# Kernel optimization log

Hardware: AMD Instinct MI355X
Metric: run time of the kernel (lower is better)

The kernel has to match this reference:

```python
"""One layer of a hybrid decoder trunk with parallel head groups (Hymba-style).

Inputs:
  x          (BATCH, SEQ, D_MODEL)   residual stream
  w_in       (DEPTH, D_MODEL, D_IN_PROJ) single combined input projection
  w_out      (DEPTH, D_MIX, D_MODEL)  single output projection
  norm_pre   (DEPTH, D_MODEL)         sandwich pre-norm gain
  norm_post  (DEPTH, D_MODEL)         sandwich post-norm gain
  gn_sb      (DEPTH, SB_WIDTH)        output RMSNorm gain, stick-breaking group
  gn_sw      (DEPTH, SW_WIDTH)        output RMSNorm gain, sliding-window group
  sinks      (DEPTH, SW_HEADS)        learned attention-sink logits
  rel_bias   (N_BUCKETS, SW_HEADS)    T5 relative-position bias, shared by all layers
Output: (BATCH, SEQ, D_MODEL)
"""
import math
import jax, jax.numpy as jnp
from jax import lax

D_MODEL = 2048
BATCH = 1
SEQ = 16384
DEPTH = 1

HEAD_DIM = 64
D_MIX = D_MODEL
SB_HEADS = 16
SW_HEADS = 16
SW_KV_HEADS = 4
SB_WIDTH = SB_HEADS * HEAD_DIM
SW_WIDTH = SW_HEADS * HEAD_DIM
SW_KV_WIDTH = SW_KV_HEADS * HEAD_DIM
WINDOW = 128
BLOCK = 128
N_BUCKETS = 32
MAX_DISTANCE = 128
RMS_EPS = 1e-6
SPLIT_POINTS = (
    SB_WIDTH,
    2 * SB_WIDTH,
    3 * SB_WIDTH,
    4 * SB_WIDTH,
    4 * SB_WIDTH + SW_WIDTH,
    4 * SB_WIDTH + SW_WIDTH + SW_KV_WIDTH,
    4 * SB_WIDTH + SW_WIDTH + 2 * SW_KV_WIDTH,
)
D_IN_PROJ = 4 * SB_WIDTH + 2 * SW_WIDTH + 2 * SW_KV_WIDTH


def rmsnorm(x, g):
    xf = x.astype(jnp.float32)
    y = xf * lax.rsqrt(jnp.mean(xf * xf, axis=-1, keepdims=True) + RMS_EPS)
    return (y * g.astype(jnp.float32)).astype(x.dtype)


def t5_bucket(dist):
    """Causal T5 bucketing of distance t - s (>= 0): 16 exact buckets, 16 log-spaced up to MAX_DISTANCE."""
    n = jnp.maximum(dist, 0)
    max_exact = N_BUCKETS // 2
    nf = jnp.maximum(n, 1).astype(jnp.float32)
    large = max_exact + (jnp.log(nf / max_exact) / math.log(MAX_DISTANCE / max_exact)
                         * (N_BUCKETS - max_exact)).astype(jnp.int32)
    large = jnp.minimum(large, N_BUCKETS - 1)
    return jnp.where(n < max_exact, n, large)


def stick_breaking_attention(q, k, v):
    """q,k,v: (B, S, SB_WIDTH). A[t,s] = beta_ts * prod_{s<j<t}(1-beta_tj), beta = sigmoid(q.k/sqrt(d)), s < t."""
    b, s = q.shape[:2]
    nb = s // BLOCK
    scale = HEAD_DIM ** -0.5
    qh = q.reshape(b, nb, BLOCK, SB_HEADS, HEAD_DIM).transpose(1, 0, 2, 3, 4)
    kh = k.reshape(b, s, SB_HEADS, HEAD_DIM)
    vh = v.reshape(b, s, SB_HEADS, HEAD_DIM).astype(jnp.float32)
    key_pos = jnp.arange(s)

    def one_block(args):
        q_blk, blk = args
        z = jnp.einsum('bqhd,bshd->bhqs', q_blk, kh).astype(jnp.float32) * scale
        q_pos = blk * BLOCK + jnp.arange(BLOCK)
        before = key_pos[None, :] < q_pos[:, None]
        log_1m_beta = jnp.where(before, jax.nn.log_sigmoid(-z), 0.0)
        suffix = lax.cumsum(log_1m_beta, axis=3, reverse=True) - log_1m_beta
        w = jnp.where(before, jnp.exp(jax.nn.log_sigmoid(z) + suffix), 0.0)
        return jnp.einsum('bhqs,bshd->bqhd', w, vh)

    out = lax.map(one_block, (qh, jnp.arange(nb)))
    return out.transpose(1, 0, 2, 3, 4).reshape(b, s, SB_WIDTH).astype(q.dtype)


def sliding_window_gqa(q, k, v, sinks, rel_bias):
    """q: (B,S,SW_WIDTH), k,v: (B,S,SW_KV_WIDTH). Window: 0 <= t-s < WINDOW, per-head sink logit, T5 bias."""
    b, s = q.shape[:2]
    nb = s // BLOCK
    grp = SW_HEADS // SW_KV_HEADS
    scale = HEAD_DIM ** -0.5
    qb = q.reshape(b, nb, BLOCK, SW_KV_HEADS, grp, HEAD_DIM)
    kh = k.reshape(b, s, SW_KV_HEADS, HEAD_DIM)
    vh = v.reshape(b, s, SW_KV_HEADS, HEAD_DIM)
    pad = ((0, 0), (BLOCK, 0), (0, 0), (0, 0))
    kp = jnp.pad(kh, pad)
    vp = jnp.pad(vh, pad)
    kb = jnp.concatenate([kp[:, :s].reshape(b, nb, BLOCK, SW_KV_HEADS, HEAD_DIM),
                          kh.reshape(b, nb, BLOCK, SW_KV_HEADS, HEAD_DIM)], axis=2)
    vb = jnp.concatenate([vp[:, :s].reshape(b, nb, BLOCK, SW_KV_HEADS, HEAD_DIM),
                          vh.reshape(b, nb, BLOCK, SW_KV_HEADS, HEAD_DIM)], axis=2)
    logits = jnp.einsum('bnqhgd,bnchd->bnhgqc', qb, kb).astype(jnp.float32) * scale

    qi = jnp.arange(BLOCK)[:, None]
    ci = jnp.arange(2 * BLOCK)[None, :]
    dist = qi + BLOCK - ci
    bias = rel_bias.astype(jnp.float32)[t5_bucket(dist)]
    bias = bias.transpose(2, 0, 1).reshape(SW_KV_HEADS, grp, BLOCK, 2 * BLOCK)
    in_window = (dist >= 0) & (dist < WINDOW)
    key_pos = jnp.arange(nb)[:, None] * BLOCK - BLOCK + ci
    valid = in_window[None] & (key_pos >= 0)[:, None, :]
    logits = jnp.where(valid[None, :, None, None], logits + bias, -jnp.inf)

    sink = sinks.astype(jnp.float32).reshape(SW_KV_HEADS, grp)[None, None, :, :, None, None]
    m = jnp.maximum(jnp.max(logits, axis=-1, keepdims=True), sink)
    p = jnp.exp(logits - m)
    denom = jnp.sum(p, axis=-1, keepdims=True) + jnp.exp(sink - m)
    out = jnp.einsum('bnhgqc,bnchd->bnqhgd', p / denom, vb.astype(jnp.float32))
    return out.reshape(b, s, SW_WIDTH).astype(q.dtype)


def setup_inputs(seed: int = 0) -> dict:
    key = jax.random.key(seed)
    ks = jax.random.split(key, 9)
    x = jax.random.normal(ks[0], (BATCH, SEQ, D_MODEL), jnp.float32)
    w_in = jax.random.normal(ks[1], (DEPTH, D_MODEL, D_IN_PROJ), jnp.float32) * D_MODEL ** -0.5
    w_out = jax.random.normal(ks[2], (DEPTH, D_MIX, D_MODEL), jnp.float32) * D_MIX ** -0.5
    norm_pre = 1.0 + 0.02 * jax.random.normal(ks[3], (DEPTH, D_MODEL), jnp.float32)
    norm_post = 1.0 + 0.02 * jax.random.normal(ks[4], (DEPTH, D_MODEL), jnp.float32)
    gn_sb = 1.0 + 0.02 * jax.random.normal(ks[5], (DEPTH, SB_WIDTH), jnp.float32)
    gn_sw = 1.0 + 0.02 * jax.random.normal(ks[6], (DEPTH, SW_WIDTH), jnp.float32)
    sinks = 0.5 * jax.random.normal(ks[7], (DEPTH, SW_HEADS), jnp.float32)
    rel_bias = 0.1 * jax.random.normal(ks[8], (N_BUCKETS, SW_HEADS), jnp.float32)
    return {"x": x, "w_in": w_in, "w_out": w_out, "norm_pre": norm_pre, "norm_post": norm_post,
            "gn_sb": gn_sb, "gn_sw": gn_sw, "sinks": sinks, "rel_bias": rel_bias}


def reference(x, w_in, w_out, norm_pre, norm_post, gn_sb, gn_sw, sinks, rel_bias):
    h = x
    for l in range(DEPTH):
        u = rmsnorm(h, norm_pre[l])
        proj = jnp.einsum('bsd,de->bse', u, w_in[l])
        q_sb, k_sb, v_sb, z_sb, q_sw, k_sw, v_sw, z_sw = jnp.split(proj, SPLIT_POINTS, axis=-1)
        o_sb = stick_breaking_attention(q_sb, k_sb, v_sb)
        o_sw = sliding_window_gqa(q_sw, k_sw, v_sw, sinks[l], rel_bias)
        o_sb = rmsnorm(o_sb, gn_sb[l]) * jax.nn.silu(z_sb)
        o_sw = rmsnorm(o_sw, gn_sw[l]) * jax.nn.silu(z_sw)
        y = jnp.einsum('bse,ed->bsd', jnp.concatenate([o_sb, o_sw], axis=-1), w_out[l])
        h = h + rmsnorm(y, norm_post[l])
    return h
```

## Files before the change

### kernel.hip

```cpp
#include <hip/hip_runtime.h>
#include <cstdio>
#include <cstdint>

#ifndef MK_N_LAUNCHES
#define MK_N_LAUNCHES 1
#endif

namespace pg8 {
#define PG8_LAS __attribute__((address_space(3)))
typedef unsigned short bf16_t;
typedef short bf16x8 __attribute__((ext_vector_type(8)));
typedef float f32x4 __attribute__((ext_vector_type(4)));
typedef unsigned u32x4 __attribute__((ext_vector_type(4)));
constexpr int BM = 256, BK = 64, HALF = 128, HTB = HALF * BK * 2  , STAGE_BYTES = 8 * HTB, NXCD = 8, WGM = 8;

__host__ __device__ __forceinline__ int lds_byte(int r, int c) { const int st = (r >> 4) * 2 + (c >> 5), rr = r & 15, cc = c & 31, ob = rr * 64 + cc * 2; return st * 1024 + (ob ^ (((ob >> 9) & 1) << 5)); }
__host__ __device__ __forceinline__ void stage_rc(int b, int& R, int& C) { const int st = b / 1024, sb = b % 1024, swz = sb ^ (((sb >> 9) & 1) << 5); R = (st >> 1) * 16 + swz / 64; C = (st & 1) * 32 + (swz % 64) / 2; }
__host__ __device__ __forceinline__ int perm32(int rho) { const int n = rho >> 4, i = rho & 15; return 8 * (i >> 2) + 4 * n + (i & 3); }

struct Unit { int pm, pn; };
struct Gemm { const bf16_t* A; const bf16_t* Bt; int M, N, K; };

struct StaticOrder {
    int nM, nN, nwg, G, c;
    __host__ __device__ void init(int M, int N, int G_, int c_) { nM = M / BM; nN = N / BM; nwg = nM * nN; G = G_; c = c_; }
    __host__ __device__ bool next(int i, Unit& u) const {
        const long L = (long)i * G + c; if (L >= nwg) return false;
        int wgid = (int)L; { const int q = nwg / NXCD, r = nwg % NXCD, xcd = wgid % NXCD, off = wgid / NXCD; wgid = (xcd < r ? xcd * (q + 1) : r * (q + 1) + (xcd - r) * q) + off; }
        const int nig = WGM * nN, gid = wgid / nig, fm = gid * WGM, gsz = (nM - fm) < WGM ? (nM - fm) : WGM;
        u.pm = fm + ((wgid % nig) % gsz); u.pn = (wgid % nig) / gsz; return true;
    }
    __device__ __forceinline__ void a_ready(const Unit&) const {}
    __device__ __forceinline__ void done(const Unit&) const {}
};

__device__ __forceinline__ unsigned cvt_pk_bf16(float lo, float hi) { unsigned r; asm volatile("v_cvt_pk_bf16_f32 %0, %1, %2" : "=v"(r) : "v"(lo), "v"(hi)); return r; }

struct EpiProj {
    static constexpr bool PERM = true, AFTER_DRAIN = false, MID = false;
    bf16_t* O; int ldc; float qscale;
    __device__ __forceinline__ void mid(f32x4 (&)[2][2][4][2], int, int, int) const {}
    __device__ __forceinline__ void operator()(const f32x4 (&acc)[2][2][4][2], const Unit& u, int wr, int wc, int fr, int fq, int) const {
        const int row0 = u.pm * BM + wr * 64 + fr; const int colt = u.pn * BM;
        const float sc = (u.pn < 4 || (u.pn >= 16 && u.pn < 20)) ? qscale : 1.f;
        const int col0 = colt + wc * 32 + 8 * fq;
#pragma unroll
        for (int ai = 0; ai < 2; ++ai)
#pragma unroll
            for (int m = 0; m < 4; ++m) { bf16_t* rowp = O + (size_t)(row0 + ai * HALF + m * 16) * ldc + col0;
#pragma unroll
                for (int bj = 0; bj < 2; ++bj) { const f32x4 v0 = acc[ai][bj][m][0] * sc, v1 = acc[ai][bj][m][1] * sc;
                    u32x4 w; w.x = cvt_pk_bf16(v0[0], v0[1]); w.y = cvt_pk_bf16(v0[2], v0[3]); w.z = cvt_pk_bf16(v1[0], v1[1]); w.w = cvt_pk_bf16(v1[2], v1[3]);
                    *(u32x4*)(rowp + bj * HALF) = w; } }
    }
};
struct EpiY {
    static constexpr bool PERM = true, AFTER_DRAIN = false, MID = true;
    typedef float f32x2v __attribute__((ext_vector_type(2)));
    bf16_t* Y; int ldc; float* ssq; const PG8_LAS f32x2v* tab;
    __device__ __forceinline__ void mid(f32x4 (&acc)[2][2][4][2], int ui, int wr, int fr) const {
#pragma unroll
        for (int ai = 0; ai < 2; ++ai)
#pragma unroll
            for (int m = 0; m < 4; ++m) { const float r = tab[ui * BM + ai * HALF + wr * 64 + m * 16 + fr].x;
#pragma unroll
                for (int bj = 0; bj < 2; ++bj)
#pragma unroll
                    for (int n = 0; n < 2; ++n) acc[ai][bj][m][n] = acc[ai][bj][m][n] * r; }
    }
    __device__ __forceinline__ void operator()(const f32x4 (&acc)[2][2][4][2], const Unit& u, int wr, int wc, int fr, int fq, int ui) const {
        const int row0 = u.pm * BM + wr * 64 + fr; const int col0 = u.pn * BM + wc * 32 + 8 * fq;
#pragma unroll
        for (int ai = 0; ai < 2; ++ai)
#pragma unroll
            for (int m = 0; m < 4; ++m) { const int row = row0 + ai * HALF + m * 16; const float f = tab[ui * BM + ai * HALF + wr * 64 + m * 16 + fr].y;
                bf16_t* rowp = Y + (size_t)row * ldc + col0; float s = 0.f;
#pragma unroll
                for (int bj = 0; bj < 2; ++bj) { const f32x4 v0 = acc[ai][bj][m][0] * f, v1 = acc[ai][bj][m][1] * f;
                    s += (v0[0] * v0[0] + v0[1] * v0[1]) + (v0[2] * v0[2] + v0[3] * v0[3]) + (v1[0] * v1[0] + v1[1] * v1[1]) + (v1[2] * v1[2] + v1[3] * v1[3]);
                    u32x4 w; w.x = cvt_pk_bf16(v0[0], v0[1]); w.y = cvt_pk_bf16(v0[2], v0[3]); w.z = cvt_pk_bf16(v1[0], v1[1]); w.w = cvt_pk_bf16(v1[2], v1[3]);
                    *(u32x4*)(rowp + bj * HALF) = w; }
                s += __shfl_xor(s, 16); s += __shfl_xor(s, 32);
                if (fq == 0) ssq[(size_t)row * 32 + u.pn * 4 + wc] = s; }
    }
};

template <class Epi, class Sched, bool ALIGN_EPI = false, bool SP2 = false>
__device__ __forceinline__ void gemm_phase(PG8_LAS unsigned char* lds, const Gemm g, const Sched& S, const Epi& E) {
    const int tid = threadIdx.x, wid = __builtin_amdgcn_readfirstlane(tid >> 6), lane = tid & 63, wr = wid >> 2, wc = wid & 3, fr = lane & 15, fq = lane >> 4;
    const int K = g.K, nt = K / BK;
    unsigned voffA[2], voffB[2];
#pragma unroll
    for (int i = 0; i < 2; ++i) { int R, C; stage_rc(tid * 16 + i * 8192, R, C); const int Rb = Epi::PERM ? ((R & ~31) + perm32(R & 31)) : R;
        voffA[i] = (unsigned)(R * K + C) * 2u; voffB[i] = (unsigned)(Rb * K + C) * 2u; }
    const size_t kstep = (size_t)(BK * 2);
    const size_t hstep = (size_t)HALF * K * 2;
    const size_t tstep = 2 * hstep;
    const unsigned ldsw = (unsigned)wid * 1024u;
    const int aoff = lds_byte(wr * 64 + fr, fq * 8), boff = lds_byte(wc * 32 + fr, fq * 8);
#define PG8_SA(b, h) (((b) * 2 + (h)) * HTB)
#define PG8_SB(b, h) ((4 + (b) * 2 + (h)) * HTB)
#define PG8_STAGE(bufoff, gbase, voff) do { _Pragma("unroll") for (int _i = 0; _i < 2; ++_i) \
        __builtin_amdgcn_global_load_lds((const unsigned*)((const char*)(gbase) + (voff)[_i]), (PG8_LAS unsigned*)(lds + (bufoff) + ldsw + _i * 8192), 16, 0, 0); } while (0)
#define PG8_LDA(dst, b, h) do { _Pragma("unroll") for (int m = 0; m < 4; ++m) _Pragma("unroll") for (int k = 0; k < 2; ++k) dst[m][k] = *(const PG8_LAS bf16x8*)(lds + PG8_SA(b, h) + aoff + m * 2048 + k * 1024); } while (0)
#define PG8_LDB(dst, b, h) do { _Pragma("unroll") for (int n = 0; n < 2; ++n) _Pragma("unroll") for (int k = 0; k < 2; ++k) dst[n][k] = *(const PG8_LAS bf16x8*)(lds + PG8_SB(b, h) + boff + n * 2048 + k * 1024); } while (0)
#define PG8_MMA(ai, bj, At, Bt) do { __builtin_amdgcn_s_setprio(1); _Pragma("unroll") for (int m = 0; m < 4; ++m) _Pragma("unroll") for (int n = 0; n < 2; ++n) _Pragma("unroll") for (int k = 0; k < 2; ++k) \
        acc[ai][bj][m][n] = __builtin_amdgcn_mfma_f32_16x16x32_bf16(Bt[n][k], At[m][k], acc[ai][bj][m][n], 0, 0, 0); __builtin_amdgcn_s_setprio(0); } while (0)
#define PG8_WAIT_V(n) asm volatile("s_waitcnt vmcnt(" #n ")" ::: "memory")
#define PG8_WAIT_L(n) asm volatile("s_waitcnt lgkmcnt(" #n ")" ::: "memory")
#define PG8_BAR __builtin_amdgcn_s_barrier()
#define PG8_SCHED __builtin_amdgcn_sched_barrier(0)
    Unit cur, nxt; int ui = 0;
    if (!S.next(0, cur)) return;
    f32x4 acc[2][2][4][2];
#pragma unroll
    for (int a = 0; a < 2; ++a)
#pragma unroll
        for (int b = 0; b < 2; ++b)
#pragma unroll
            for (int m = 0; m < 4; ++m)
#pragma unroll
                for (int n = 0; n < 2; ++n) acc[a][b][m][n] = (f32x4){0.f, 0.f, 0.f, 0.f};
    bf16x8 At[4][2], B0[2][2], B1[2][2];
    const char* cA = (const char*)g.A + (size_t)cur.pm * tstep; const char* cB = (const char*)g.Bt + (size_t)cur.pn * tstep;
    S.a_ready(cur);
    if constexpr (SP2) {
        PG8_STAGE(PG8_SB(0, 0), cB, voffB); PG8_STAGE(PG8_SB(0, 1), cB + hstep, voffB); PG8_STAGE(PG8_SA(0, 0), cA, voffA); PG8_STAGE(PG8_SA(0, 1), cA + hstep, voffA);
        if (wr == 1) PG8_BAR;
        PG8_WAIT_V(2); PG8_BAR;
        PG8_STAGE(PG8_SB(1, 0), cB + kstep, voffB); PG8_STAGE(PG8_SA(1, 0), cA + kstep, voffA); PG8_STAGE(PG8_SB(1, 1), cB + hstep + kstep, voffB);
        PG8_WAIT_V(6); PG8_BAR;
    } else {
        PG8_STAGE(PG8_SB(0, 0), cB, voffB); PG8_STAGE(PG8_SA(0, 0), cA, voffA); PG8_STAGE(PG8_SB(0, 1), cB + hstep, voffB); PG8_STAGE(PG8_SA(0, 1), cA + hstep, voffA);
        if (wr == 1) PG8_BAR;
        PG8_WAIT_V(4); PG8_BAR;
        PG8_STAGE(PG8_SB(1, 0), cB + kstep, voffB); PG8_STAGE(PG8_SA(1, 0), cA + kstep, voffA); PG8_STAGE(PG8_SB(1, 1), cB + hstep + kstep, voffB);
        PG8_WAIT_V(6); PG8_BAR;
    }
    for (;;) {
        const bool has_next = S.next(ui + 1, nxt);
        const char* nA = has_next ? (const char*)g.A + (size_t)nxt.pm * tstep : cA; const char* nB = has_next ? (const char*)g.Bt + (size_t)nxt.pn * tstep : cB;
        for (int t = 0; t < nt; t += 2) {
            const bool last = (t == nt - 2);
            const char* a1 = cA + (size_t)(t + 1) * kstep;
            const char* a2 = last ? nA : cA + (size_t)(t + 2) * kstep; const char* b2 = last ? nB : cB + (size_t)(t + 2) * kstep;
            const char* a3 = a2 + kstep; const char* b3 = b2 + kstep;
            if (last && has_next) S.a_ready(nxt);
            if constexpr (Epi::MID) { if (t == nt / 2) { E.mid(acc, ui, wr, fr); PG8_SCHED; } }
            if constexpr (SP2) {
            PG8_LDB(B0, 0, 0); PG8_LDB(B1, 0, 1); PG8_SCHED; PG8_LDA(At, 0, 0); PG8_STAGE(PG8_SA(1, 1), a1 + hstep, voffA);
            PG8_WAIT_V(8); PG8_WAIT_L(0); PG8_BAR; PG8_MMA(0, 0, At, B0); PG8_MMA(0, 1, At, B1); PG8_BAR; PG8_SCHED;
            PG8_LDA(At, 0, 1); PG8_STAGE(PG8_SB(0, 0), b2, voffB); PG8_STAGE(PG8_SB(0, 1), b2 + hstep, voffB); PG8_STAGE(PG8_SA(0, 0), a2, voffA);
            PG8_WAIT_V(8); PG8_WAIT_L(0); PG8_BAR; PG8_MMA(1, 0, At, B0); PG8_MMA(1, 1, At, B1); PG8_BAR; PG8_SCHED;
            PG8_LDB(B0, 1, 0); PG8_LDB(B1, 1, 1); PG8_SCHED; PG8_LDA(At, 1, 0); PG8_STAGE(PG8_SA(0, 1), a2 + hstep, voffA);
            PG8_WAIT_V(8); PG8_WAIT_L(0); PG8_BAR; PG8_MMA(0, 0, At, B0); PG8_MMA(0, 1, At, B1); PG8_BAR; PG8_SCHED;
            PG8_LDA(At, 1, 1); PG8_STAGE(PG8_SB(1, 0), b3, voffB); PG8_STAGE(PG8_SB(1, 1), b3 + hstep, voffB); PG8_STAGE(PG8_SA(1, 0), a3, voffA);
            PG8_WAIT_V(8); PG8_WAIT_L(0); PG8_BAR; PG8_MMA(1, 0, At, B0); PG8_MMA(1, 1, At, B1); PG8_BAR; PG8_SCHED;
            } else {
            PG8_LDB(B0, 0, 0); PG8_SCHED; PG8_LDA(At, 0, 0); PG8_STAGE(PG8_SA(1, 1), a1 + hstep, voffA);
            PG8_WAIT_L(8); PG8_BAR; PG8_WAIT_L(0); PG8_MMA(0, 0, At, B0); PG8_BAR; PG8_SCHED;
            PG8_LDB(B1, 0, 1); PG8_STAGE(PG8_SB(0, 0), b2, voffB);
            PG8_BAR; PG8_WAIT_L(0); PG8_MMA(0, 1, At, B1); PG8_BAR;
            PG8_LDA(At, 0, 1); PG8_STAGE(PG8_SA(0, 0), a2, voffA);
            PG8_BAR; PG8_WAIT_L(0); PG8_MMA(1, 0, At, B0); PG8_BAR; PG8_SCHED;
            PG8_STAGE(PG8_SB(0, 1), b2 + hstep, voffB);
            PG8_WAIT_V(6); PG8_BAR; PG8_MMA(1, 1, At, B1); PG8_BAR;
            PG8_LDB(B0, 1, 0); PG8_SCHED; PG8_LDA(At, 1, 0); PG8_STAGE(PG8_SA(0, 1), a2 + hstep, voffA);
            PG8_WAIT_L(8); PG8_BAR; PG8_WAIT_L(0); PG8_MMA(0, 0, At, B0); PG8_BAR; PG8_SCHED;
            PG8_LDB(B1, 1, 1); PG8_STAGE(PG8_SB(1, 0), b3, voffB);
            PG8_BAR; PG8_WAIT_L(0); PG8_MMA(0, 1, At, B1); PG8_BAR;
            PG8_LDA(At, 1, 1); PG8_STAGE(PG8_SA(1, 0), a3, voffA);
            PG8_BAR; PG8_WAIT_L(0); PG8_MMA(1, 0, At, B0); PG8_BAR; PG8_SCHED;
            PG8_STAGE(PG8_SB(1, 1), b3 + hstep, voffB);
            PG8_WAIT_V(6); PG8_BAR; PG8_MMA(1, 1, At, B1); PG8_BAR;
            }
        }
        if constexpr (ALIGN_EPI) { if (wr == 0) PG8_BAR; }
        if constexpr (!Epi::AFTER_DRAIN) { E(acc, cur, wr, wc, fr, fq, ui); S.done(cur); }
        if (!has_next) break;
#pragma unroll
        for (int a = 0; a < 2; ++a)
#pragma unroll
            for (int b = 0; b < 2; ++b)
#pragma unroll
                for (int m = 0; m < 4; ++m)
#pragma unroll
                    for (int n = 0; n < 2; ++n) acc[a][b][m][n] = (f32x4){0.f, 0.f, 0.f, 0.f};
        cur = nxt; cA = nA; cB = nB; ++ui;
        if constexpr (ALIGN_EPI) { if (wr == 1) PG8_BAR; }
    }
    PG8_WAIT_V(0);
    if constexpr (!ALIGN_EPI) { if (wr == 0) PG8_BAR; }
    PG8_BAR;
#undef PG8_SA
#undef PG8_SB
#undef PG8_STAGE
#undef PG8_LDA
#undef PG8_LDB
#undef PG8_MMA
#undef PG8_WAIT_V
#undef PG8_WAIT_L
#undef PG8_BAR
#undef PG8_SCHED
}
}

constexpr int NWAVES = 8;
constexpr int N_LAUNCHES = MK_N_LAUNCHES;
constexpr int PER_PHASE = 5;
constexpr int M = 16384, DM = 2048, NP = 6656, HD = 64;
constexpr int C_QSB = 0, C_KSB = 1024, C_VSB = 2048, C_ZSB = 3072, C_QSW = 4096, C_KSW = 5120, C_VSW = 5376, C_ZSW = 5632;
constexpr float RMS_EPS = 1e-6f;
constexpr float LOG2E = 1.4426950408889634f;
constexpr float QSCALE = 0.125f * LOG2E;

constexpr size_t MiB = 1u << 20;
constexpr size_t WS_CTL = 0, CTL_ZERO_BYTES = 1 * MiB;
constexpr size_t WS_WIN = 2 * MiB;
constexpr size_t WS_WOUT = 28 * MiB;
constexpr size_t WS_SSQ1 = 36 * MiB;
constexpr size_t WS_SSQ2 = 38 * MiB;
constexpr size_t WS_XN = 40 * MiB;
constexpr size_t WS_A2 = 104 * MiB;
constexpr size_t WS_PROJ = 168 * MiB;
constexpr size_t WS_Y = 376 * MiB;
constexpr size_t WS_END = 440 * MiB;
constexpr int CW_TMO = 0, CW_CODE = 1;
constexpr int CW_BAR = 4096;

constexpr int RING_OFF = 0, RING_BYTES = 131072;
constexpr int LDSCTL_OFF = RING_BYTES, MISC_OFF = LDSCTL_OFF + 320;
constexpr int TAB_OFF = RING_BYTES + 1024;
constexpr int LDS_BYTES = 147456;
static_assert(TAB_OFF + 4096 <= LDS_BYTES && MISC_OFF + 128 <= TAB_OFF, "LDS map");

#define GAS __attribute__((address_space(1)))
#define LAS __attribute__((address_space(3)))
typedef unsigned short bf16;
typedef unsigned v4u __attribute__((ext_vector_type(4)));
typedef unsigned v2u __attribute__((ext_vector_type(2)));
typedef float f32x4 __attribute__((ext_vector_type(4)));
typedef float f32x2 __attribute__((ext_vector_type(2)));
typedef float f32x16 __attribute__((ext_vector_type(16)));
typedef short bf16x8 __attribute__((ext_vector_type(8)));
typedef short s16x4 __attribute__((ext_vector_type(4)));
typedef GAS unsigned gu32;
#define RLX_AGENT __ATOMIC_RELAXED, __HIP_MEMORY_SCOPE_AGENT
#define LDS_WAIT() asm volatile("s_waitcnt lgkmcnt(0)" ::: "memory")
#define VM_WAIT() asm volatile("s_waitcnt vmcnt(0)" ::: "memory")
__device__ __forceinline__ unsigned f2bf(float f) { unsigned u = __builtin_bit_cast(unsigned, f); return (u + 0x7fffu + ((u >> 16) & 1u)) >> 16; }
__device__ __forceinline__ unsigned pk2(float lo, float hi) { return f2bf(lo) | (f2bf(hi) << 16); }
__device__ __forceinline__ float bf_lo(unsigned w) { return __builtin_bit_cast(float, w << 16); }
__device__ __forceinline__ float bf_hi(unsigned w) { return __builtin_bit_cast(float, w & 0xffff0000u); }

#define XB_TMO      128
#define XB_XCNT(j)  (256  + 64 * (j))
#define XB_XSUB(j)  (1280 + 64 * (j))
#define XB_XGEN(j)  (2304 + 64 * (j))
#define XB_TOP      3328
#define XB_TOPGEN   3392
#define XCD_BAR_WORDS 3456
#define XB_SPIN_CAP (1u << 18)
__device__ __forceinline__ unsigned xb_ld(unsigned* p)              { return __hip_atomic_load(p, __ATOMIC_RELAXED, __HIP_MEMORY_SCOPE_AGENT); }
__device__ __forceinline__ unsigned xb_add(unsigned* p, unsigned v) { return __hip_atomic_fetch_add(p, v, __ATOMIC_RELAXED, __HIP_MEMORY_SCOPE_AGENT); }
__device__ __forceinline__ unsigned xb_xcc_id() { return (unsigned)__builtin_amdgcn_s_getreg((3 << 11) | 20) & 0xFu; }
#define XB_SPIN(cond, bar) do { unsigned _sp = 0; while (cond) { __builtin_amdgcn_s_sleep(1); \
    if ((++_sp & 255u) == 0u) { if (xb_ld(&(bar)[XB_TMO])) break; if (_sp > XB_SPIN_CAP) { atomicAdd(&(bar)[XB_TMO], 1u); break; } } } } while (0)
struct XcdBarrier { unsigned* bar; unsigned x; volatile LAS unsigned* st; };
__device__ __forceinline__ XcdBarrier xcd_barrier_post(unsigned* bar, volatile LAS unsigned* st) {
    XcdBarrier b; b.bar = bar; b.x = xb_xcc_id(); b.st = st;
    if (threadIdx.x == 0) (void)xb_add(&bar[XB_XCNT(b.x)], 1u);
    return b;
}
__device__ __forceinline__ void xcd_barrier_complete(unsigned* bar, unsigned x, unsigned& nloc, unsigned& nx) {
    const unsigned G = gridDim.x * gridDim.y * gridDim.z;
    unsigned sum, cnt, mine, sp = 0u;
    for (;;) {
        sum = 0u; cnt = 0u; mine = 0u;
#pragma unroll
        for (unsigned j = 0; j < 16; ++j) { const unsigned c = xb_ld(&bar[XB_XCNT(j)]); sum += c; cnt += (c > 0u) ? 1u : 0u; mine = (j == x) ? c : mine; }
        if (sum == G) break;
        __builtin_amdgcn_s_sleep(1);
        if ((++sp & 255u) == 0u) { if (xb_ld(&bar[XB_TMO])) break; if (sp > XB_SPIN_CAP) { atomicAdd(&bar[XB_TMO], 1u); break; } }
    }
    nloc = mine > 0u ? mine : 1u; nx = cnt > 0u ? cnt : 1u;
}
__device__ __forceinline__ void xcd_barrier(const XcdBarrier& b) {
    asm volatile("s_waitcnt vmcnt(0)" ::: "memory");
    __syncthreads();
    if (threadIdx.x == 0) {
        unsigned* bar = b.bar;
        __builtin_amdgcn_s_waitcnt(0);
        unsigned nloc = b.st[0], nx = b.st[1];
        if (nloc == 0u) { xcd_barrier_complete(bar, b.x, nloc, nx); b.st[0] = nloc; b.st[1] = nx; }
        const unsigned old = xb_add(&bar[XB_XSUB(b.x)], 1u);
        const unsigned gen = old / nloc;
        if (old + 1u == (gen + 1u) * nloc) {
            __builtin_amdgcn_fence(__ATOMIC_RELEASE, "agent");
            asm volatile("s_waitcnt vmcnt(0)" ::: "memory");
            const unsigned og = xb_add(&bar[XB_TOP], 1u);
            const unsigned tg = og / nx;
            if (og + 1u == (tg + 1u) * nx) xb_add(&bar[XB_TOPGEN], 1u);
            else XB_SPIN(xb_ld(&bar[XB_TOPGEN]) == tg, bar);
            __builtin_amdgcn_fence(__ATOMIC_ACQUIRE, "agent");
            xb_add(&bar[XB_XGEN(b.x)], 1u);
            asm volatile("s_waitcnt vmcnt(0)" ::: "memory");
        } else {
            XB_SPIN(xb_ld(&bar[XB_XGEN(b.x)]) == gen, bar);
            __builtin_amdgcn_fence(__ATOMIC_ACQUIRE, "agent");
            asm volatile("s_waitcnt vmcnt(0)" ::: "memory");
        }
    }
    __syncthreads();
}

struct Frame {
    LAS unsigned char* lds;
    volatile LAS unsigned* MISC;
    gu32* ctl;
    int tid, lane, wave;
    int vcu, G;
    const float *x, *w_in, *w_out, *g_pre, *g_post, *gn_sb, *gn_sw, *sinks, *rel_bias; float* out;
    bf16 *WinT, *WoutT, *XN, *A2, *PROJ, *Y; float *SSQ1, *SSQ2;
};

__device__ __forceinline__ float wave_sum(float v) {
#pragma unroll
    for (int o = 1; o < 64; o <<= 1) v += __shfl_xor(v, o);
    return v;
}
__device__ __forceinline__ void p0_transpose_item(const float* W, int K, int N, bf16* WT, LAS float* scr, int item, int lane) {
    const int nblk = N / 32, kb = item / nblk, nb = item % nblk, k0 = 64 * kb, n0 = 32 * nb;
#pragma unroll 8
    for (int i = 0; i < 32; ++i) { const int kk = 2 * i + (lane >> 5); scr[kk * 33 + (lane & 31)] = W[(size_t)(k0 + kk) * N + n0 + (lane & 31)]; }
    LDS_WAIT(); asm volatile("" ::: "memory");
    const int c = lane & 7;
#pragma unroll
    for (int j = 0; j < 4; ++j) { const int n = (lane >> 3) + 8 * j; const LAS float* s = scr + (8 * c) * 33 + n;
        v4u o; o.x = pk2(s[0 * 33], s[1 * 33]); o.y = pk2(s[2 * 33], s[3 * 33]); o.z = pk2(s[4 * 33], s[5 * 33]); o.w = pk2(s[6 * 33], s[7 * 33]);
        *(GAS v4u*)(WT + (size_t)(n0 + n) * K + k0 + 8 * c) = o; }
    LDS_WAIT(); asm volatile("" ::: "memory");
}
__device__ __forceinline__ void rms_row_to_bf16(int lane, const float* xrow, const float* g, bf16* orow) {
    const GAS f32x4* xr = (const GAS f32x4*)xrow + lane; const GAS f32x4* gr = (const GAS f32x4*)g + lane;
    f32x4 v[8]; float s = 0.f;
#pragma unroll
    for (int j = 0; j < 8; ++j) { v[j] = xr[64 * j]; s += (v[j].x * v[j].x + v[j].y * v[j].y) + (v[j].z * v[j].z + v[j].w * v[j].w); }
    const float rstd = 1.f / sqrtf(wave_sum(s) * (1.f / DM) + RMS_EPS);
    GAS v2u* o8 = (GAS v2u*)orow + lane;
#pragma unroll
    for (int j = 0; j < 8; ++j) { const f32x4 gg = gr[64 * j]; v2u o; o.x = pk2(v[j].x * rstd * gg.x, v[j].y * rstd * gg.y); o.y = pk2(v[j].z * rstd * gg.z, v[j].w * rstd * gg.w); o8[64 * j] = o; }
}
__device__ __forceinline__ void p0_prologue(Frame& F) {
    LAS float* scr = (LAS float*)(F.lds + RING_OFF + F.wave * 16384);
    const int gw = F.vcu * NWAVES + F.wave, NGW = F.G * NWAVES;
    constexpr int I_IN = (DM / 64) * (NP / 32), I_OUT = (DM / 64) * (DM / 32);
    for (int it = gw; it < I_IN + I_OUT; it += NGW) {
        if (it < I_IN) p0_transpose_item(F.w_in, DM, NP, F.WinT, scr, it, F.lane);
        else p0_transpose_item(F.w_out, DM, DM, F.WoutT, scr, it - I_IN, F.lane);
    }
    for (int m = gw; m < M; m += NGW) rms_row_to_bf16(F.lane, F.x + (size_t)m * DM, F.g_pre, F.XN + (size_t)m * DM);
}
__device__ __forceinline__ void p4_final(Frame& F) {
    const int gw = F.vcu * NWAVES + F.wave, NGW = F.G * NWAVES;
    for (int m = gw; m < M; m += NGW) {
        float s = (F.lane < 32) ? *(const GAS float*)(F.SSQ2 + (size_t)m * 32 + F.lane) : 0.f;
        const float rs = 1.f / sqrtf(wave_sum(s) * (1.f / DM) + RMS_EPS);
        const GAS f32x4* xr = (const GAS f32x4*)(F.x + (size_t)m * DM) + F.lane; const GAS f32x4* gr = (const GAS f32x4*)F.g_post + F.lane;
        const GAS v2u* yr = (const GAS v2u*)(F.Y + (size_t)m * DM) + F.lane; GAS f32x4* orow = (GAS f32x4*)(F.out + (size_t)m * DM) + F.lane;
#pragma unroll
        for (int j = 0; j < 8; ++j) { const f32x4 xv = xr[64 * j], gg = gr[64 * j]; const v2u yv = yr[64 * j];
            f32x4 o; o.x = xv.x + bf_lo(yv.x) * rs * gg.x; o.y = xv.y + bf_hi(yv.x) * rs * gg.y; o.z = xv.z + bf_lo(yv.y) * rs * gg.z; o.w = xv.w + bf_hi(yv.y) * rs * gg.w;
            orow[64 * j] = o; }
    }
}

namespace att {
constexpr int NSLOT = 12, KB = 4096;
constexpr int L_K = 0, L_V = NSLOT * KB, L_TBL = 2 * NSLOT * KB, L_FLG = L_TBL + 1024, L_END = L_FLG + 64;
constexpr int STG_PITCH = 272, STG_WAVE = 32 * STG_PITCH;
static_assert(L_END <= RING_BYTES && 8 * STG_WAVE <= L_TBL, "attention LDS map");
__device__ __forceinline__ int crow(int r, int hi) { return (r & 3) + 8 * (r >> 2) + 4 * hi; }
__device__ __forceinline__ float swap_lo(float v, float& hi_out) {
    auto rr = __builtin_amdgcn_permlane32_swap(__float_as_uint(v), __float_as_uint(v), false, false);
    hi_out = __uint_as_float(rr[1]); return __uint_as_float(rr[0]);
}
typedef short v4i16_t __attribute__((ext_vector_type(4)));
__device__ __forceinline__ s16x4 vtr(const LAS unsigned char* p) { return __builtin_bit_cast(s16x4, __builtin_amdgcn_ds_read_tr16_b64_v4i16((LAS v4i16_t*)p)); }

template <bool SB>
__device__ __forceinline__ void unit(Frame& F, int head, int qt) {
    const int tid = F.tid, lane = F.lane, wid = F.wave, r32 = lane & 31, hh = lane >> 5;
    LAS unsigned char* ring = F.lds + RING_OFF;
    volatile LAS unsigned* flg = (volatile LAS unsigned*)(ring + L_FLG);
    LAS float* tbl = (LAS float*)(ring + L_TBL);
    const int T0 = qt * 8, q0w = qt * 256 + wid * 32;
    const int qcol = SB ? C_QSB + head * HD : C_QSW + head * HD;
    const int kcol = SB ? C_KSB + head * HD : C_KSW + (head >> 2) * HD;
    const int vcol = SB ? C_VSB + head * HD : C_VSW + (head >> 2) * HD;
    const int zcol = SB ? C_ZSB + head * HD : C_ZSW + head * HD;
    const int lrow = (tid >> 3) & 31, lch = tid & 7;
    const bf16* lsrc = F.PROJ + (size_t)lrow * NP + (tid < 256 ? kcol : vcol) + lch * 8;
    const int ldst = (tid < 256 ? L_K : L_V) + lrow * 128 + lch * 16;
    if (tid < 16) flg[tid] = 0u;
    if (!SB) {
        if (tid < 192) { const int dist = 159 - tid; float v = -INFINITY;
            if (dist >= 0 && dist < 128) { int b = dist; if (dist >= 16) { b = 16 + (int)(logf((float)dist * (1.f / 16.f)) / 2.0794415416798357f * 16.f); b = b > 31 ? 31 : b; }
                v = F.rel_bias[b * 16 + head] * LOG2E; }
            tbl[tid] = v; }
    }
    {
        v4u pre[8];
#pragma unroll
        for (int i = 0; i < 8; ++i) pre[i] = *(const GAS v4u*)(lsrc + (size_t)(T0 + i) * 32 * NP);
#pragma unroll
        for (int i = 0; i < 8; ++i) *(LAS v4u*)(ring + ldst + ((T0 + i) % NSLOT) * KB) = pre[i];
    }
    bf16x8 qr[4];
    { const bf16* qp = F.PROJ + (size_t)(q0w + r32) * NP + qcol + hh * 8;
#pragma unroll
      for (int d0 = 0; d0 < 4; ++d0) qr[d0] = *(const GAS bf16x8*)(qp + d0 * 16); }
    f32x16 o0 = {}, o1 = {};
    float carry = 1.f;
    float mrun = SB ? 0.f : F.sinks[head] * LOG2E, lrun = 1.f;
    bool done = false;
    __syncthreads();
    const int kbase = r32 * 128 + hh * 16;
    const int vbase = (4 * hh + ((lane & 15) >> 2)) * 128 + (16 * ((lane >> 4) & 1) + 4 * (lane & 3)) * 2;
    for (int j = 0;; ++j) {
        const int kt = T0 + wid - j;
        const bool act = (kt >= 0) && !done;
        const int xt = T0 - j - 1; const bool pf = xt >= 0;
        v4u pre1 = {};
        if (pf) pre1 = *(const GAS v4u*)(lsrc + (size_t)xt * 32 * NP);
        if (act) {
            const int slot = kt % NSLOT;
            const LAS unsigned char* kp = ring + L_K + slot * KB + kbase;
            const LAS unsigned char* vp = ring + L_V + slot * KB + vbase;
            f32x16 p;
            if (SB) p = (f32x16){};
            else { const LAS float* tb = tbl + (159 - 32 * j - r32 + 4 * hh);
#pragma unroll
                for (int r = 0; r < 16; ++r) p[r] = tb[crow(r, 0)]; }
#pragma unroll
            for (int d0 = 0; d0 < 4; ++d0) { const bf16x8 kf = *(const LAS bf16x8*)(kp + d0 * 32); p = __builtin_amdgcn_mfma_f32_32x32x16_bf16(kf, qr[d0], p, 0, 0, 0); }
            float w[16];
            if (SB) {
                float s[16];
#pragma unroll
                for (int r = 0; r < 16; ++r) { const float zc = fminf(p[r], 100.f); float e = __builtin_amdgcn_exp2f(zc); float u = __builtin_amdgcn_rcpf(1.f + e);
                    if (j == 0) { const bool msk = crow(r, hh) >= r32; e = msk ? 0.f : e; u = msk ? 1.f : u; }
                    w[r] = e; s[r] = u; }
                float r1[4], P[4];
#pragma unroll
                for (int g = 0; g < 4; ++g) { s[4 * g + 2] *= s[4 * g + 3]; s[4 * g + 1] *= s[4 * g + 2]; s[4 * g] *= s[4 * g + 1]; const float r0 = swap_lo(s[4 * g], r1[g]); P[g] = r0 * r1[g]; }
                float A[4]; A[3] = carry; A[2] = A[3] * P[3]; A[1] = A[2] * P[2]; A[0] = A[1] * P[1]; carry = A[0] * P[0];
#pragma unroll
                for (int g = 0; g < 4; ++g) { const float off = hh == 0 ? A[g] * r1[g] : A[g];
#pragma unroll
                    for (int i = 0; i < 4; ++i) w[4 * g + i] = w[4 * g + i] * (s[4 * g + i] * off); }
            } else {
                float rm = p[0];
#pragma unroll
                for (int r = 1; r < 16; ++r) rm = fmaxf(rm, p[r]);
                { float hi; const float lo = swap_lo(rm, hi); rm = fmaxf(lo, hi); }
                const float mn = fmaxf(mrun, rm), alpha = __builtin_amdgcn_exp2f(mrun - mn); mrun = mn;
                float sum = 0.f;
#pragma unroll
                for (int r = 0; r < 16; ++r) { w[r] = __builtin_amdgcn_exp2f(p[r] - mn); sum += w[r]; }
                { float hi; const float lo = swap_lo(sum, hi); sum = lo + hi; }
                lrun = lrun * alpha + sum;
#pragma unroll
                for (int r = 0; r < 16; ++r) { o0[r] *= alpha; o1[r] *= alpha; }
            }
#pragma unroll
            for (int s2 = 0; s2 < 2; ++s2) {
                v4u wp; wp.x = pg8::cvt_pk_bf16(w[8 * s2 + 0], w[8 * s2 + 1]); wp.y = pg8::cvt_pk_bf16(w[8 * s2 + 2], w[8 * s2 + 3]); wp.z = pg8::cvt_pk_bf16(w[8 * s2 + 4], w[8 * s2 + 5]); wp.w = pg8::cvt_pk_bf16(w[8 * s2 + 6], w[8 * s2 + 7]);
                const bf16x8 wf = __builtin_bit_cast(bf16x8, wp);
#pragma unroll
                for (int db = 0; db < 2; ++db) {
                    const s16x4 lo = vtr(vp + (16 * s2) * 128 + db * 64), hi = vtr(vp + (16 * s2 + 8) * 128 + db * 64);
                    const bf16x8 vf = (bf16x8){lo[0], lo[1], lo[2], lo[3], hi[0], hi[1], hi[2], hi[3]};
                    if (db == 0) o0 = __builtin_amdgcn_mfma_f32_32x32x16_bf16(vf, wf, o0, 0, 0, 0); else o1 = __builtin_amdgcn_mfma_f32_32x32x16_bf16(vf, wf, o1, 0, 0, 0);
                }
            }
        }
        if (SB) done = done || (kt <= 0) || __all(carry == 0.f);
        else done = done || (kt <= 0) || (j >= 4);
        if (pf) *(LAS v4u*)(ring + ldst + (xt % NSLOT) * KB) = pre1;
        if (lane == 0) flg[(j & 1) * 8 + wid] = done ? 1u : 0u;
        __syncthreads();
        unsigned alld = 1u;
#pragma unroll
        for (int i = 0; i < 8; ++i) alld &= flg[(j & 1) * 8 + i];
        if (alld) break;
    }
    if (!SB) { const float il = 1.f / lrun;
#pragma unroll
        for (int r = 0; r < 16; ++r) { o0[r] *= il; o1[r] *= il; } }
    { float ss = 0.f;
#pragma unroll
      for (int r = 0; r < 16; ++r) ss += o0[r] * o0[r] + o1[r] * o1[r];
      float hi; const float lo = swap_lo(ss, hi); ss = lo + hi;
      if (hh == 0) F.SSQ1[(size_t)(q0w + r32) * 32 + (SB ? 0 : 16) + head] = ss; }
    LAS unsigned char* stg = ring + wid * STG_WAVE;
#pragma unroll
    for (int g = 0; g < 4; ++g) {
        *(LAS f32x4*)(stg + r32 * STG_PITCH + (8 * g + 4 * hh) * 4) = (f32x4){o0[4 * g], o0[4 * g + 1], o0[4 * g + 2], o0[4 * g + 3]};
        *(LAS f32x4*)(stg + r32 * STG_PITCH + (32 + 8 * g + 4 * hh) * 4) = (f32x4){o1[4 * g], o1[4 * g + 1], o1[4 * g + 2], o1[4 * g + 3]};
    }
    LDS_WAIT(); asm volatile("" ::: "memory");
    const float* gn = SB ? F.gn_sb : F.gn_sw;
#pragma unroll
    for (int k = 0; k < 4; ++k) {
        const int piece = lane + 64 * k, row = piece >> 3, ch = piece & 7;
        const f32x4 a = *(const LAS f32x4*)(stg + row * STG_PITCH + ch * 32), b = *(const LAS f32x4*)(stg + row * STG_PITCH + ch * 32 + 16);
        const v4u zz = *(const GAS v4u*)(F.PROJ + (size_t)(q0w + row) * NP + zcol + ch * 8);
        const f32x4 g0 = *(const GAS f32x4*)(gn + head * HD + ch * 8), g1 = *(const GAS f32x4*)(gn + head * HD + ch * 8 + 4);
        float z[8] = {bf_lo(zz.x), bf_hi(zz.x), bf_lo(zz.y), bf_hi(zz.y), bf_lo(zz.z), bf_hi(zz.z), bf_lo(zz.w), bf_hi(zz.w)};
        float ov[8] = {a.x * g0.x, a.y * g0.y, a.z * g0.z, a.w * g0.w, b.x * g1.x, b.y * g1.y, b.z * g1.z, b.w * g1.w};
#pragma unroll
        for (int i = 0; i < 8; ++i) ov[i] *= z[i] * __builtin_amdgcn_rcpf(1.f + __builtin_amdgcn_exp2f(-z[i] * LOG2E));
        v4u ow; ow.x = pg8::cvt_pk_bf16(ov[0], ov[1]); ow.y = pg8::cvt_pk_bf16(ov[2], ov[3]); ow.z = pg8::cvt_pk_bf16(ov[4], ov[5]); ow.w = pg8::cvt_pk_bf16(ov[6], ov[7]);
        *(GAS v4u*)(F.A2 + (size_t)(q0w + row) * DM + (SB ? 0 : 1024) + head * HD + ch * 8) = ow;
    }
    __syncthreads();
}

__device__ __forceinline__ void phase(Frame& F) {
    for (int u = F.vcu; u < 2048; u += F.G) {
        if (u < 1024) unit<true>(F, u >> 6, u & 63);
        else unit<false>(F, (u - 1024) >> 6, u & 63);
    }
}
}

struct Args { const float* in[9]; float* out; unsigned char* ws; int ph_lo, ph_hi, li, pad; };
__global__ void __launch_bounds__(NWAVES * 64, 2) hymba_fwd(Args args) {
    extern __shared__ __attribute__((aligned(16))) unsigned char lds[];
    Frame F;
    F.lds = (LAS unsigned char*)lds;
    F.MISC = (volatile LAS unsigned*)(F.lds + MISC_OFF);
    F.tid = threadIdx.x; F.lane = F.tid & 63; F.wave = __builtin_amdgcn_readfirstlane(F.tid >> 6);
    F.G = gridDim.x; { const int bx = blockIdx.x; F.vcu = (F.G % 8 == 0) ? (bx % 8) * (F.G / 8) + bx / 8 : bx; }
    unsigned char* ws = args.ws;
    F.ctl = (gu32*)(ws + WS_CTL);
    F.x = args.in[0]; F.w_in = args.in[1]; F.w_out = args.in[2]; F.g_pre = args.in[3]; F.g_post = args.in[4]; F.gn_sb = args.in[5]; F.gn_sw = args.in[6]; F.sinks = args.in[7]; F.rel_bias = args.in[8];
    F.out = args.out;
    F.WinT = (bf16*)(ws + WS_WIN); F.WoutT = (bf16*)(ws + WS_WOUT); F.XN = (bf16*)(ws + WS_XN); F.A2 = (bf16*)(ws + WS_A2); F.PROJ = (bf16*)(ws + WS_PROJ); F.Y = (bf16*)(ws + WS_Y);
    F.SSQ1 = (float*)(ws + WS_SSQ1); F.SSQ2 = (float*)(ws + WS_SSQ2);
    for (int u = F.tid; u < (TAB_OFF - LDSCTL_OFF) / 4; u += NWAVES * 64) ((LAS unsigned*)(F.lds + LDSCTL_OFF))[u] = 0u;
    __syncthreads();
    XcdBarrier bar; bar.bar = (unsigned*)(F.ctl + CW_BAR); bar.x = 0; bar.st = nullptr;
    if (N_LAUNCHES != PER_PHASE) bar = xcd_barrier_post((unsigned*)(F.ctl + CW_BAR), F.MISC + 8);
#define GRID_BAR(seam) do { if (N_LAUNCHES == PER_PHASE) { if (F.tid == 0) __hip_atomic_store(F.ctl + CW_TMO, 0xBADBA0u | (unsigned)(seam), RLX_AGENT); } else { xcd_barrier(bar); } } while (0)
    const int lo = args.ph_lo, hi = args.ph_hi;
#define IN(k) (lo <= (k) && (k) < hi)
#define BOTH(k) (IN(k) && IN((k) + 1))

    if (IN(0)) { p0_prologue(F); if (BOTH(0)) GRID_BAR(0); }

    if (IN(1)) {
        pg8::Gemm g{F.XN, F.WinT, M, NP, DM}; pg8::StaticOrder S; S.init(M, NP, F.G, (int)blockIdx.x);
        pg8::EpiProj E{F.PROJ, NP, QSCALE};
        pg8::gemm_phase<pg8::EpiProj, pg8::StaticOrder, true, true>(F.lds + RING_OFF, g, S, E);
        if (BOTH(1)) GRID_BAR(1);
    }

    if (IN(2)) { att::phase(F); if (BOTH(2)) GRID_BAR(2); }

    if (IN(3)) {
        pg8::StaticOrder S; S.init(M, DM, F.G, (int)blockIdx.x);
        LAS f32x2* tab = (LAS f32x2*)(F.lds + TAB_OFF);
        { const int ui = F.tid >> 8, row = F.tid & 255; pg8::Unit u;
          if (S.next(ui, u)) { const GAS f32x4* sp = (const GAS f32x4*)(F.SSQ1 + (size_t)(u.pm * 256 + row) * 32);
              float a = 0.f, b = 0.f;
#pragma unroll
              for (int i = 0; i < 4; ++i) { const f32x4 v = sp[i], w = sp[4 + i]; a += (v.x + v.y) + (v.z + v.w); b += (w.x + w.y) + (w.z + w.w); }
              const float rsb = 1.f / sqrtf(a * (1.f / 1024.f) + RMS_EPS), rsw = 1.f / sqrtf(b * (1.f / 1024.f) + RMS_EPS);
              tab[ui * 256 + row] = (f32x2){rsb / rsw, rsw}; } }
        __syncthreads();
        pg8::Gemm g{F.A2, F.WoutT, M, DM, DM};
        pg8::EpiY E{F.Y, DM, F.SSQ2, (const LAS pg8::EpiY::f32x2v*)tab};
        pg8::gemm_phase<pg8::EpiY, pg8::StaticOrder, true, true>(F.lds + RING_OFF, g, S, E);
        if (BOTH(3)) GRID_BAR(3);
    }

    if (IN(4)) { p4_final(F); }
#undef IN
#undef BOTH
}

extern "C" void kernel_launch(void* const* d_in, const int* in_sizes, int n_in, void* d_out, int out_size, void* d_ws, size_t ws_size, hipStream_t stream) {
    static int grid = 0;
    if (grid == 0) {
        if (n_in != 9 || in_sizes[0] != M * DM || out_size != M * DM || ws_size < WS_END) { fprintf(stderr, "kernel_launch: unexpected shapes (n_in %d, in0 %d, out %d, ws %zu); nothing launched\n", n_in, n_in > 0 ? in_sizes[0] : -1, out_size, ws_size); grid = -1; return; }
        int dev = 0, cus = 0, per_cu = 0;
        if (hipGetDevice(&dev) != hipSuccess || hipDeviceGetAttribute(&cus, hipDeviceAttributeMultiprocessorCount, dev) != hipSuccess) { fprintf(stderr, "kernel_launch: device query failed\n"); grid = -1; return; }
        if (hipFuncSetAttribute((const void*)hymba_fwd, hipFuncAttributeMaxDynamicSharedMemorySize, LDS_BYTES) != hipSuccess) { fprintf(stderr, "kernel_launch: hipFuncSetAttribute failed\n"); grid = -1; return; }
        if (hipOccupancyMaxActiveBlocksPerMultiprocessor(&per_cu, (const void*)hymba_fwd, NWAVES * 64, LDS_BYTES) != hipSuccess || per_cu < 1) { fprintf(stderr, "kernel_launch: occupancy query reports %d workgroups per CU\n", per_cu); per_cu = 1; }
        (void)hipGetLastError();
        grid = cus;
    }
    if (grid < 0) return;
    if (hipMemsetAsync((char*)d_ws + WS_CTL, 0, CTL_ZERO_BYTES, stream) != hipSuccess) { fprintf(stderr, "kernel_launch: hipMemsetAsync failed\n"); return; }
    Args a{};
    for (int i = 0; i < 9; ++i) a.in[i] = (const float*)d_in[i];
    a.out = (float*)d_out; a.ws = (unsigned char*)d_ws;
    for (int li = 0; li < N_LAUNCHES; ++li) {
        a.ph_lo = (N_LAUNCHES == PER_PHASE) ? li : 0; a.ph_hi = (N_LAUNCHES == PER_PHASE) ? li + 1 : PER_PHASE; a.li = li;
        hipLaunchKernelGGL(hymba_fwd, dim3(grid), dim3(NWAVES * 64), LDS_BYTES, stream, a);
        const hipError_t le = hipPeekAtLastError();
        if (le != hipSuccess) { fprintf(stderr, "kernel_launch: launch %d failed: %s\n", li, hipGetErrorName(le)); break; }
    }
}
```

Baseline: 750.4 us.

## Restructure attention into per-head streaming with split KV/Q/Z buffers and blocked layouts

```diff
diff --git a/kernel.hip b/kernel.hip
--- a/kernel.hip
+++ b/kernel.hip
@@ -2,6 +2,18 @@
 #include <cstdio>
 #include <cstdint>
 
+#ifndef MK_ATT_EXTRA
+#define MK_ATT_EXTRA 0
+#endif
+#ifndef MK_ATT_DUP
+#define MK_ATT_DUP 1
+#endif
+#ifndef MK_ATT_DUPST
+#define MK_ATT_DUPST 1
+#endif
+#ifndef MK_REPEAT
+#define MK_REPEAT -1
+#endif
 #ifndef MK_N_LAUNCHES
 #define MK_N_LAUNCHES 1
 #endif
@@ -37,25 +49,43 @@
 __device__ __forceinline__ unsigned cvt_pk_bf16(float lo, float hi) { unsigned r; asm volatile("v_cvt_pk_bf16_f32 %0, %1, %2" : "=v"(r) : "v"(lo), "v"(hi)); return r; }
 
 struct EpiProj {
-    static constexpr bool PERM = true, AFTER_DRAIN = false, MID = false;
-    bf16_t* O; int ldc; float qscale;
+    static constexpr bool PERM = true, AFTER_DRAIN = false, MID = false, ABLK = false;
+    bf16_t* KV; bf16_t* QB; bf16_t* ZB; float qscale;
     __device__ __forceinline__ void mid(f32x4 (&)[2][2][4][2], int, int, int) const {}
     __device__ __forceinline__ void operator()(const f32x4 (&acc)[2][2][4][2], const Unit& u, int wr, int wc, int fr, int fq, int) const {
-        const int row0 = u.pm * BM + wr * 64 + fr; const int colt = u.pn * BM;
-        const float sc = (u.pn < 4 || (u.pn >= 16 && u.pn < 20)) ? qscale : 1.f;
-        const int col0 = colt + wc * 32 + 8 * fq;
-#pragma unroll
-        for (int ai = 0; ai < 2; ++ai)
-#pragma unroll
-            for (int m = 0; m < 4; ++m) { bf16_t* rowp = O + (size_t)(row0 + ai * HALF + m * 16) * ldc + col0;
-#pragma unroll
-                for (int bj = 0; bj < 2; ++bj) { const f32x4 v0 = acc[ai][bj][m][0] * sc, v1 = acc[ai][bj][m][1] * sc;
-                    u32x4 w; w.x = cvt_pk_bf16(v0[0], v0[1]); w.y = cvt_pk_bf16(v0[2], v0[3]); w.z = cvt_pk_bf16(v1[0], v1[1]); w.w = cvt_pk_bf16(v1[2], v1[3]);
-                    *(u32x4*)(rowp + bj * HALF) = w; } }
+        const int pn = u.pn, row0 = u.pm * BM + wr * 64 + fr;
+        const bool isq = pn < 4 || (pn >= 16 && pn < 20), gate = (pn >= 12 && pn < 16) || pn >= 22;
+        const float sc = isq ? qscale : 1.f;
+        if (isq || gate) {
+            bf16_t* base = isq ? QB : ZB;
+            const int colt = (pn < 16 ? (pn & 3) * BM : 1024 + ((pn - (isq ? 16 : 22)) * BM)) + wc * 32 + 8 * fq;
+#pragma unroll
+            for (int ai = 0; ai < 2; ++ai)
+#pragma unroll
+                for (int m = 0; m < 4; ++m) { const int row = row0 + ai * HALF + m * 16;
+#pragma unroll
+                    for (int bj = 0; bj < 2; ++bj) { f32x4 v0 = acc[ai][bj][m][0] * sc, v1 = acc[ai][bj][m][1] * sc;
+                        if (gate) {
+#pragma unroll
+                            for (int j = 0; j < 4; ++j) { v0[j] = v0[j] * __builtin_amdgcn_rcpf(1.f + __builtin_amdgcn_exp2f(v0[j] * -1.4426950408889634f)); v1[j] = v1[j] * __builtin_amdgcn_rcpf(1.f + __builtin_amdgcn_exp2f(v1[j] * -1.4426950408889634f)); } }
+                        u32x4 w; w.x = cvt_pk_bf16(v0[0], v0[1]); w.y = cvt_pk_bf16(v0[2], v0[3]); w.z = cvt_pk_bf16(v1[0], v1[1]); w.w = cvt_pk_bf16(v1[2], v1[3]);
+                        const int col = colt + bj * HALF;
+                        *(u32x4*)(base + ((size_t)(row >> 5) * 256 + (col >> 3)) * 256 + (row & 31) * 8) = w; } }
+        } else {
+            const int colt = (pn < 12 ? (pn - 4) * BM : 2048 + (pn - 20) * BM) + wc * 32 + 8 * fq;
+#pragma unroll
+            for (int ai = 0; ai < 2; ++ai)
+#pragma unroll
+                for (int m = 0; m < 4; ++m) { bf16_t* rowp = KV + (size_t)(row0 + ai * HALF + m * 16) * 2560 + colt;
+#pragma unroll
+                    for (int bj = 0; bj < 2; ++bj) { const f32x4 v0 = acc[ai][bj][m][0], v1 = acc[ai][bj][m][1];
+                        u32x4 w; w.x = cvt_pk_bf16(v0[0], v0[1]); w.y = cvt_pk_bf16(v0[2], v0[3]); w.z = cvt_pk_bf16(v1[0], v1[1]); w.w = cvt_pk_bf16(v1[2], v1[3]);
+                        *(u32x4*)(rowp + bj * HALF) = w; } }
+        }
     }
 };
 struct EpiY {
-    static constexpr bool PERM = true, AFTER_DRAIN = false, MID = true;
+    static constexpr bool PERM = true, AFTER_DRAIN = false, MID = true, ABLK = true;
     typedef float f32x2v __attribute__((ext_vector_type(2)));
     bf16_t* Y; int ldc; float* ssq; const PG8_LAS f32x2v* tab;
     __device__ __forceinline__ void mid(f32x4 (&acc)[2][2][4][2], int ui, int wr, int fr) const {
@@ -92,8 +122,9 @@
     unsigned voffA[2], voffB[2];
 #pragma unroll
     for (int i = 0; i < 2; ++i) { int R, C; stage_rc(tid * 16 + i * 8192, R, C); const int Rb = Epi::PERM ? ((R & ~31) + perm32(R & 31)) : R;
-        voffA[i] = (unsigned)(R * K + C) * 2u; voffB[i] = (unsigned)(Rb * K + C) * 2u; }
+        voffA[i] = Epi::ABLK ? (unsigned)((((R >> 5) * (K >> 3) + (C >> 3)) * 256 + (R & 31) * 8) * 2) : (unsigned)(R * K + C) * 2u; voffB[i] = (unsigned)(Rb * K + C) * 2u; }
     const size_t kstep = (size_t)(BK * 2);
+    const size_t kstepA = Epi::ABLK ? (size_t)(8 * 512) : kstep;
     const size_t hstep = (size_t)HALF * K * 2;
     const size_t tstep = 2 * hstep;
     const unsigned ldsw = (unsigned)wid * 1024u;
@@ -128,13 +159,13 @@
         PG8_STAGE(PG8_SB(0, 0), cB, voffB); PG8_STAGE(PG8_SB(0, 1), cB + hstep, voffB); PG8_STAGE(PG8_SA(0, 0), cA, voffA); PG8_STAGE(PG8_SA(0, 1), cA + hstep, voffA);
         if (wr == 1) PG8_BAR;
         PG8_WAIT_V(2); PG8_BAR;
-        PG8_STAGE(PG8_SB(1, 0), cB + kstep, voffB); PG8_STAGE(PG8_SA(1, 0), cA + kstep, voffA); PG8_STAGE(PG8_SB(1, 1), cB + hstep + kstep, voffB);
+        PG8_STAGE(PG8_SB(1, 0), cB + kstep, voffB); PG8_STAGE(PG8_SA(1, 0), cA + kstepA, voffA); PG8_STAGE(PG8_SB(1, 1), cB + hstep + kstep, voffB);
         PG8_WAIT_V(6); PG8_BAR;
     } else {
         PG8_STAGE(PG8_SB(0, 0), cB, voffB); PG8_STAGE(PG8_SA(0, 0), cA, voffA); PG8_STAGE(PG8_SB(0, 1), cB + hstep, voffB); PG8_STAGE(PG8_SA(0, 1), cA + hstep, voffA);
         if (wr == 1) PG8_BAR;
         PG8_WAIT_V(4); PG8_BAR;
-        PG8_STAGE(PG8_SB(1, 0), cB + kstep, voffB); PG8_STAGE(PG8_SA(1, 0), cA + kstep, voffA); PG8_STAGE(PG8_SB(1, 1), cB + hstep + kstep, voffB);
+        PG8_STAGE(PG8_SB(1, 0), cB + kstep, voffB); PG8_STAGE(PG8_SA(1, 0), cA + kstepA, voffA); PG8_STAGE(PG8_SB(1, 1), cB + hstep + kstep, voffB);
         PG8_WAIT_V(6); PG8_BAR;
     }
     for (;;) {
@@ -142,9 +173,9 @@
         const char* nA = has_next ? (const char*)g.A + (size_t)nxt.pm * tstep : cA; const char* nB = has_next ? (const char*)g.Bt + (size_t)nxt.pn * tstep : cB;
         for (int t = 0; t < nt; t += 2) {
             const bool last = (t == nt - 2);
-            const char* a1 = cA + (size_t)(t + 1) * kstep;
-            const char* a2 = last ? nA : cA + (size_t)(t + 2) * kstep; const char* b2 = last ? nB : cB + (size_t)(t + 2) * kstep;
-            const char* a3 = a2 + kstep; const char* b3 = b2 + kstep;
+            const char* a1 = cA + (size_t)(t + 1) * kstepA;
+            const char* a2 = last ? nA : cA + (size_t)(t + 2) * kstepA; const char* b2 = last ? nB : cB + (size_t)(t + 2) * kstep;
+            const char* a3 = a2 + kstepA; const char* b3 = b2 + kstep;
             if (last && has_next) S.a_ready(nxt);
             if constexpr (Epi::MID) { if (t == nt / 2) { E.mid(acc, ui, wr, fr); PG8_SCHED; } }
             if constexpr (SP2) {
@@ -209,7 +240,10 @@
 constexpr int N_LAUNCHES = MK_N_LAUNCHES;
 constexpr int PER_PHASE = 5;
 constexpr int M = 16384, DM = 2048, NP = 6656, HD = 64;
-constexpr int C_QSB = 0, C_KSB = 1024, C_VSB = 2048, C_ZSB = 3072, C_QSW = 4096, C_KSW = 5120, C_VSW = 5376, C_ZSW = 5632;
+constexpr int NKV = 2560;
+constexpr int KV_KSB = 0, KV_VSB = 1024, KV_KSW = 2048, KV_VSW = 2304;
+__host__ __device__ __forceinline__ int cperm(int p) { return 16 * ((p >> 3) & 3) + 8 * ((p >> 2) & 1) + 4 * (p >> 5) + (p & 3); }
+__host__ __device__ __forceinline__ size_t b32_off(int row, int col) { return ((size_t)(row >> 5) * 256 + (col >> 3)) * 256 + (row & 31) * 8 + (col & 7); }
 constexpr float RMS_EPS = 1e-6f;
 constexpr float LOG2E = 1.4426950408889634f;
 constexpr float QSCALE = 0.125f * LOG2E;
@@ -221,10 +255,12 @@
 constexpr size_t WS_SSQ1 = 36 * MiB;
 constexpr size_t WS_SSQ2 = 38 * MiB;
 constexpr size_t WS_XN = 40 * MiB;
+constexpr size_t WS_Y = WS_XN;
 constexpr size_t WS_A2 = 104 * MiB;
-constexpr size_t WS_PROJ = 168 * MiB;
-constexpr size_t WS_Y = 376 * MiB;
-constexpr size_t WS_END = 440 * MiB;
+constexpr size_t WS_KV = 168 * MiB;
+constexpr size_t WS_QB = 248 * MiB;
+constexpr size_t WS_ZB = 312 * MiB;
+constexpr size_t WS_END = 376 * MiB;
 constexpr int CW_TMO = 0, CW_CODE = 1;
 constexpr int CW_BAR = 4096;
 
@@ -321,7 +357,7 @@
     int tid, lane, wave;
     int vcu, G;
     const float *x, *w_in, *w_out, *g_pre, *g_post, *gn_sb, *gn_sw, *sinks, *rel_bias; float* out;
-    bf16 *WinT, *WoutT, *XN, *A2, *PROJ, *Y; float *SSQ1, *SSQ2;
+    bf16 *WinT, *WoutT, *XN, *A2, *KV, *QB, *ZB, *Y; float *SSQ1, *SSQ2;
 };
 
 __device__ __forceinline__ float wave_sum(float v) {
@@ -329,15 +365,20 @@
     for (int o = 1; o < 64; o <<= 1) v += __shfl_xor(v, o);
     return v;
 }
-__device__ __forceinline__ void p0_transpose_item(const float* W, int K, int N, bf16* WT, LAS float* scr, int item, int lane) {
+template <int MODE>
+__device__ __forceinline__ void p0_transpose_item(const float* W, int K, int N, bf16* WT, LAS float* scr, int item, int lane, const float* gsb, const float* gsw) {
     const int nblk = N / 32, kb = item / nblk, nb = item % nblk, k0 = 64 * kb, n0 = 32 * nb;
+    int ncol = n0 + (lane & 31);
+    if (MODE == 1) { const bool gate = (n0 >= 3072 && n0 < 4096) || n0 >= 5632; if (gate) ncol = (ncol & ~63) + cperm(ncol & 63); }
 #pragma unroll 8
-    for (int i = 0; i < 32; ++i) { const int kk = 2 * i + (lane >> 5); scr[kk * 33 + (lane & 31)] = W[(size_t)(k0 + kk) * N + n0 + (lane & 31)]; }
+    for (int i = 0; i < 32; ++i) { const int kk = 2 * i + (lane >> 5); int krow = k0 + kk; float gmul = 1.f;
+        if (MODE == 2) { krow = k0 + cperm(kk); gmul = krow < 1024 ? gsb[krow] : gsw[krow - 1024]; }
+        scr[kk * 33 + (lane & 31)] = W[(size_t)krow * N + ncol] * gmul; }
     LDS_WAIT(); asm volatile("" ::: "memory");
     const int c = lane & 7;
 #pragma unroll
-    for (int j = 0; j < 4; ++j) { const int n = (lane >> 3) + 8 * j; const LAS float* s = scr + (8 * c) * 33 + n;
-        v4u o; o.x = pk2(s[0 * 33], s[1 * 33]); o.y = pk2(s[2 * 33], s[3 * 33]); o.z = pk2(s[4 * 33], s[5 * 33]); o.w = pk2(s[6 * 33], s[7 * 33]);
+    for (int j = 0; j < 4; ++j) { const int n = (lane >> 3) + 8 * j; const LAS float* sp = scr + (8 * c) * 33 + n;
+        v4u o; o.x = pk2(sp[0 * 33], sp[1 * 33]); o.y = pk2(sp[2 * 33], sp[3 * 33]); o.z = pk2(sp[4 * 33], sp[5 * 33]); o.w = pk2(sp[6 * 33], sp[7 * 33]);
         *(GAS v4u*)(WT + (size_t)(n0 + n) * K + k0 + 8 * c) = o; }
     LDS_WAIT(); asm volatile("" ::: "memory");
 }
@@ -356,8 +397,8 @@
     const int gw = F.vcu * NWAVES + F.wave, NGW = F.G * NWAVES;
     constexpr int I_IN = (DM / 64) * (NP / 32), I_OUT = (DM / 64) * (DM / 32);
     for (int it = gw; it < I_IN + I_OUT; it += NGW) {
-        if (it < I_IN) p0_transpose_item(F.w_in, DM, NP, F.WinT, scr, it, F.lane);
-        else p0_transpose_item(F.w_out, DM, DM, F.WoutT, scr, it - I_IN, F.lane);
+        if (it < I_IN) p0_transpose_item<1>(F.w_in, DM, NP, F.WinT, scr, it, F.lane, nullptr, nullptr);
+        else p0_transpose_item<2>(F.w_out, DM, DM, F.WoutT, scr, it - I_IN, F.lane, F.gn_sb, F.gn_sw);
     }
     for (int m = gw; m < M; m += NGW) rms_row_to_bf16(F.lane, F.x + (size_t)m * DM, F.g_pre, F.XN + (size_t)m * DM);
 }
@@ -376,161 +417,200 @@
 }
 
 namespace att {
-constexpr int NSLOT = 12, KB = 4096;
-constexpr int L_K = 0, L_V = NSLOT * KB, L_TBL = 2 * NSLOT * KB, L_FLG = L_TBL + 1024, L_END = L_FLG + 64;
-constexpr int STG_PITCH = 272, STG_WAVE = 32 * STG_PITCH;
-static_assert(L_END <= RING_BYTES && 8 * STG_WAVE <= L_TBL, "attention LDS map");
+constexpr int NSLOT = 16, KB = 4096;
+constexpr int DEPTH = 4;
+#define ATT_N_EARLY 21
+#define ATT_N_LATE 8
+static_assert(2 * DEPTH + 13 == ATT_N_EARLY && 2 * DEPTH == ATT_N_LATE, "wait counts");
+constexpr int L_K = 0, L_V = NSLOT * KB;
+constexpr int X_TBL = RING_BYTES + 1024, X_FLG = RING_BYTES + 2048, X_TRASH = RING_BYTES + 4096;
+static_assert(L_V + NSLOT * KB <= RING_BYTES && X_TRASH + 8 * 1024 <= LDS_BYTES, "attention LDS map");
 __device__ __forceinline__ int crow(int r, int hi) { return (r & 3) + 8 * (r >> 2) + 4 * hi; }
 __device__ __forceinline__ float swap_lo(float v, float& hi_out) {
     auto rr = __builtin_amdgcn_permlane32_swap(__float_as_uint(v), __float_as_uint(v), false, false);
     hi_out = __uint_as_float(rr[1]); return __uint_as_float(rr[0]);
 }
+__device__ __forceinline__ float min_s(float a, float b) { return __builtin_amdgcn_fmed3f(a, -INFINITY, b); }
 typedef short v4i16_t __attribute__((ext_vector_type(4)));
 __device__ __forceinline__ s16x4 vtr(const LAS unsigned char* p) { return __builtin_bit_cast(s16x4, __builtin_amdgcn_ds_read_tr16_b64_v4i16((LAS v4i16_t*)p)); }
+__device__ __forceinline__ void glds16(const void* gsrc, unsigned lds_dst) { unsigned keep;
+    asm volatile("s_mov_b32 %0, m0\n\ts_mov_b32 m0, %2\n\ts_nop 0\n\tglobal_load_lds_dwordx4 %1, off\n\ts_mov_b32 m0, %0" : "=&s"(keep) : "v"(gsrc), "s"(lds_dst) : "memory"); }
+__device__ __forceinline__ void dma(const Frame& F, const bf16* dsrc, int tile) {
+    const int t = tile < 0 ? 0 : tile;
+    const unsigned off = tile < 0 ? (unsigned)(X_TRASH + F.wave * 1024) : (unsigned)(RING_OFF + (F.wave >> 2) * L_V + (tile & (NSLOT - 1)) * KB + (F.wave & 3) * 1024);
+    glds16(dsrc + (size_t)t * 32 * NKV, (unsigned)__builtin_amdgcn_readfirstlane((unsigned)(uintptr_t)F.lds + off));
+}
+#define ATT_STEPBAR_(N) asm volatile("s_waitcnt vmcnt(" #N ") lgkmcnt(0)\n\ts_barrier" ::: "memory")
+#define ATT_STEPBAR(N) ATT_STEPBAR_(N)
+__device__ __forceinline__ void ld_q(bf16x8 (&q)[4], const bf16* p) {
+    asm volatile("global_load_dwordx4 %0, %4, off\n\tglobal_load_dwordx4 %1, %4, off offset:1024\n\tglobal_load_dwordx4 %2, %4, off offset:2048\n\tglobal_load_dwordx4 %3, %4, off offset:3072"
+                 : "=&v"(q[0]), "=&v"(q[1]), "=&v"(q[2]), "=&v"(q[3]) : "v"(p) : "memory"); }
+__device__ __forceinline__ void ld_z(v4u (&z)[4], const bf16* p) {
+    asm volatile("global_load_dwordx4 %0, %4, off\n\tglobal_load_dwordx4 %1, %4, off offset:512\n\tglobal_load_dwordx4 %2, %4, off offset:1024\n\tglobal_load_dwordx4 %3, %4, off offset:1536"
+                 : "=&v"(z[0]), "=&v"(z[1]), "=&v"(z[2]), "=&v"(z[3]) : "v"(p) : "memory"); }
+#define ATT_PIN(q, z) asm volatile("" : "+v"(q[0]), "+v"(q[1]), "+v"(q[2]), "+v"(q[3]), "+v"(z[0]), "+v"(z[1]), "+v"(z[2]), "+v"(z[3]))
 
 template <bool SB>
-__device__ __forceinline__ void unit(Frame& F, int head, int qt) {
-    const int tid = F.tid, lane = F.lane, wid = F.wave, r32 = lane & 31, hh = lane >> 5;
+__device__ __forceinline__ void stream(Frame& F, const int head, const int chunk) {
+    const int lane = F.lane, wid = F.wave, r32 = lane & 31, hh = lane >> 5;
+    __builtin_amdgcn_s_waitcnt(0);
     LAS unsigned char* ring = F.lds + RING_OFF;
-    volatile LAS unsigned* flg = (volatile LAS unsigned*)(ring + L_FLG);
-    LAS float* tbl = (LAS float*)(ring + L_TBL);
-    const int T0 = qt * 8, q0w = qt * 256 + wid * 32;
-    const int qcol = SB ? C_QSB + head * HD : C_QSW + head * HD;
-    const int kcol = SB ? C_KSB + head * HD : C_KSW + (head >> 2) * HD;
-    const int vcol = SB ? C_VSB + head * HD : C_VSW + (head >> 2) * HD;
-    const int zcol = SB ? C_ZSB + head * HD : C_ZSW + head * HD;
-    const int lrow = (tid >> 3) & 31, lch = tid & 7;
-    const bf16* lsrc = F.PROJ + (size_t)lrow * NP + (tid < 256 ? kcol : vcol) + lch * 8;
-    const int ldst = (tid < 256 ? L_K : L_V) + lrow * 128 + lch * 16;
-    if (tid < 16) flg[tid] = 0u;
+    volatile LAS unsigned char* flg = (volatile LAS unsigned char*)(F.lds + X_FLG);
+    LAS float* tbl = (LAS float*)(F.lds + X_TBL);
+    const int kcol = SB ? KV_KSB + head * HD : KV_KSW + (head >> 2) * HD;
+    const int vcol = SB ? KV_VSB + head * HD : KV_VSW + (head >> 2) * HD;
+    const bf16* dsrc;
+    { const int row = 8 * (wid & 3) + (lane >> 3), cp = lane & 7;
+      const int ch = (wid < 4) ? (cp ^ ((row >> 1) & 7)) : (cp ^ (((row >> 1) & 1) << 2));
+      dsrc = F.KV + (size_t)row * NKV + ((wid < 4) ? kcol : vcol) + ch * 8; }
     if (!SB) {
-        if (tid < 192) { const int dist = 159 - tid; float v = -INFINITY;
+        if (F.tid < 192) { const int dist = 159 - F.tid; float v = -INFINITY;
             if (dist >= 0 && dist < 128) { int b = dist; if (dist >= 16) { b = 16 + (int)(logf((float)dist * (1.f / 16.f)) / 2.0794415416798357f * 16.f); b = b > 31 ? 31 : b; }
                 v = F.rel_bias[b * 16 + head] * LOG2E; }
-            tbl[tid] = v; }
-    }
-    {
-        v4u pre[8];
-#pragma unroll
-        for (int i = 0; i < 8; ++i) pre[i] = *(const GAS v4u*)(lsrc + (size_t)(T0 + i) * 32 * NP);
-#pragma unroll
-        for (int i = 0; i < 8; ++i) *(LAS v4u*)(ring + ldst + ((T0 + i) % NSLOT) * KB) = pre[i];
-    }
-    bf16x8 qr[4];
-    { const bf16* qp = F.PROJ + (size_t)(q0w + r32) * NP + qcol + hh * 8;
-#pragma unroll
-      for (int d0 = 0; d0 < 4; ++d0) qr[d0] = *(const GAS bf16x8*)(qp + d0 * 16); }
-    f32x16 o0 = {}, o1 = {};
-    float carry = 1.f;
-    float mrun = SB ? 0.f : F.sinks[head] * LOG2E, lrun = 1.f;
-    bool done = false;
-    __syncthreads();
-    const int kbase = r32 * 128 + hh * 16;
-    const int vbase = (4 * hh + ((lane & 15) >> 2)) * 128 + (16 * ((lane >> 4) & 1) + 4 * (lane & 3)) * 2;
-    for (int j = 0;; ++j) {
-        const int kt = T0 + wid - j;
-        const bool act = (kt >= 0) && !done;
-        const int xt = T0 - j - 1; const bool pf = xt >= 0;
-        v4u pre1 = {};
-        if (pf) pre1 = *(const GAS v4u*)(lsrc + (size_t)xt * 32 * NP);
-        if (act) {
-            const int slot = kt % NSLOT;
-            const LAS unsigned char* kp = ring + L_K + slot * KB + kbase;
-            const LAS unsigned char* vp = ring + L_V + slot * KB + vbase;
-            f32x16 p;
-            if (SB) p = (f32x16){};
-            else { const LAS float* tb = tbl + (159 - 32 * j - r32 + 4 * hh);
-#pragma unroll
-                for (int r = 0; r < 16; ++r) p[r] = tb[crow(r, 0)]; }
-#pragma unroll
-            for (int d0 = 0; d0 < 4; ++d0) { const bf16x8 kf = *(const LAS bf16x8*)(kp + d0 * 32); p = __builtin_amdgcn_mfma_f32_32x32x16_bf16(kf, qr[d0], p, 0, 0, 0); }
-            float w[16];
-            if (SB) {
-                float s[16];
-#pragma unroll
-                for (int r = 0; r < 16; ++r) { const float zc = fminf(p[r], 100.f); float e = __builtin_amdgcn_exp2f(zc); float u = __builtin_amdgcn_rcpf(1.f + e);
-                    if (j == 0) { const bool msk = crow(r, hh) >= r32; e = msk ? 0.f : e; u = msk ? 1.f : u; }
-                    w[r] = e; s[r] = u; }
-                float r1[4], P[4];
-#pragma unroll
-                for (int g = 0; g < 4; ++g) { s[4 * g + 2] *= s[4 * g + 3]; s[4 * g + 1] *= s[4 * g + 2]; s[4 * g] *= s[4 * g + 1]; const float r0 = swap_lo(s[4 * g], r1[g]); P[g] = r0 * r1[g]; }
-                float A[4]; A[3] = carry; A[2] = A[3] * P[3]; A[1] = A[2] * P[2]; A[0] = A[1] * P[1]; carry = A[0] * P[0];
-#pragma unroll
-                for (int g = 0; g < 4; ++g) { const float off = hh == 0 ? A[g] * r1[g] : A[g];
-#pragma unroll
-                    for (int i = 0; i < 4; ++i) w[4 * g + i] = w[4 * g + i] * (s[4 * g + i] * off); }
-            } else {
-                float rm = p[0];
-#pragma unroll
-                for (int r = 1; r < 16; ++r) rm = fmaxf(rm, p[r]);
-                { float hi; const float lo = swap_lo(rm, hi); rm = fmaxf(lo, hi); }
-                const float mn = fmaxf(mrun, rm), alpha = __builtin_amdgcn_exp2f(mrun - mn); mrun = mn;
-                float sum = 0.f;
-#pragma unroll
-                for (int r = 0; r < 16; ++r) { w[r] = __builtin_amdgcn_exp2f(p[r] - mn); sum += w[r]; }
-                { float hi; const float lo = swap_lo(sum, hi); sum = lo + hi; }
-                lrun = lrun * alpha + sum;
-#pragma unroll
-                for (int r = 0; r < 16; ++r) { o0[r] *= alpha; o1[r] *= alpha; }
+            tbl[F.tid] = v; }
+    }
+    const float sink2 = SB ? 0.f : F.sinks[head] * LOG2E;
+    int koff[4];
+#pragma unroll
+    for (int d0 = 0; d0 < 4; ++d0) koff[d0] = r32 * 128 + (((2 * d0 + hh) ^ ((r32 >> 1) & 7)) << 4);
+    const int vq = (lane & 15) >> 2, vxb = (vq >> 1) & 1, vcl = 2 * ((lane >> 4) & 1) + ((lane & 3) >> 1);
+    const int voff0 = (4 * hh + vq) * 128 + ((4 * vxb + vcl) << 4) + (lane & 1) * 8, voff1 = (4 * hh + vq) * 128 + ((4 * (1 - vxb) + vcl) << 4) + (lane & 1) * 8;
+    const size_t lrow = (size_t)wid * 256 * 256 + r32 * 8, hpiece = (size_t)((SB ? 0 : 128) + head * 8) * 256;
+    const bf16* qbase = F.QB + lrow + hpiece + hh * 256;
+    const bf16* zbase = F.ZB + lrow + hpiece + hh * 4 * 256;
+    bf16* abase = F.A2 + lrow + hpiece + hh * 4 * 256;
+    float* sbase = F.SSQ1 + (size_t)((SB ? 0 : 16) + head) * M + wid * 32 + r32;
+    const int qt_hi = 4 * chunk + 3;
+    int nextload = 8 * qt_hi + 7;
+    int jprev = 0, gs = 0;
+    bf16x8 qn[4]; v4u zn[4];
+    for (int qi = 0; qi < 4; ++qi) {
+        const int qt = qt_hi - qi, T0 = 8 * qt, q0 = qt * 256;
+        if (qi == 0 || nextload >= T0 || nextload < T0 - 9 || jprev < DEPTH) {
+            VM_WAIT();
+            if (nextload < T0 - 9) nextload = T0 + 7;
+            if (qi == 0) { ld_q(qn, qbase + (size_t)q0 * 2048); ld_z(zn, zbase + (size_t)q0 * 2048); }
+            const int lo = T0 - 8 < 0 ? 0 : T0 - 8;
+            for (int t = nextload; t >= lo; --t) dma(F, dsrc, t);
+            if (nextload >= lo) nextload = lo - 1;
+            ATT_STEPBAR(0);
+            ATT_PIN(qn, zn);
+        }
+        bf16x8 qr[4]; v4u zz[4];
+#pragma unroll
+        for (int d0 = 0; d0 < 4; ++d0) { qr[d0] = qn[d0]; zz[d0] = zn[d0]; }
+        { const int qnx = (qi < 3 ? q0 - 256 : q0);
+          ld_q(qn, qbase + (size_t)qnx * 2048); ld_z(zn, zbase + (size_t)qnx * 2048); }
+        f32x16 o0 = {}, o1 = {};
+        float carry = 1.f;
+        float mrun = sink2, lrun = 1.f;
+        bool done = false;
+        int j = 0, extra = 0;
+        for (;; ++j) {
+            const int kt = T0 + wid - j;
+            const bool act = (kt >= 0) && !done;
+            { const int lim = T0 - j - 8;
+              const int t0 = nextload >= lim ? nextload : -1; nextload -= (nextload >= lim);
+              const int t1 = nextload >= lim ? nextload : -1; nextload -= (nextload >= lim);
+              dma(F, dsrc, t0); dma(F, dsrc, t1); }
+            if (act) {
+              const f32x16 so0 = o0, so1 = o1; const float scarry = carry, smrun = mrun, slrun = lrun;
+              for (int rep = 0; rep < MK_ATT_DUP; ++rep) {
+                asm volatile("" ::: "memory");
+                if (MK_ATT_DUP > 1) { o0 = so0; o1 = so1; carry = scarry; mrun = smrun; lrun = slrun; }
+                const int slot = kt & (NSLOT - 1);
+                const LAS unsigned char* kp = ring + L_K + slot * KB;
+                const LAS unsigned char* vp = ring + L_V + slot * KB;
+                f32x16 p;
+                if (SB) p = (f32x16){};
+                else { const LAS float* tb = tbl + (159 - 32 * j - r32 + 4 * hh);
+#pragma unroll
+                    for (int r = 0; r < 16; ++r) p[r] = tb[crow(r, 0)]; }
+#pragma unroll
+                for (int d0 = 0; d0 < 4; ++d0) { const bf16x8 kf = *(const LAS bf16x8*)(kp + koff[d0]); p = __builtin_amdgcn_mfma_f32_32x32x16_bf16(kf, qr[d0], p, 0, 0, 0); }
+                float w[16];
+                if (SB) {
+                    float s[16];
+#pragma unroll
+                    for (int r = 0; r < 16; ++r) { s[r] = __builtin_amdgcn_rcpf(1.f + __builtin_amdgcn_exp2f(p[r])); }
+                    if (j == 0) {
+#pragma unroll
+                        for (int r = 0; r < 16; ++r) { const bool msk = crow(r, hh) >= r32; s[r] = msk ? 1.f : s[r]; }
+                    }
+#pragma unroll
+                    for (int r = 0; r < 16; ++r) w[r] = 1.f - s[r];
+                    float r1[4], P4[4];
+#pragma unroll
+                    for (int g = 0; g < 4; ++g) { s[4 * g + 2] *= s[4 * g + 3]; s[4 * g + 1] *= s[4 * g + 2]; const float gt = s[4 * g] * s[4 * g + 1]; const float r0 = swap_lo(gt, r1[g]); P4[g] = r0 * r1[g]; }
+                    float A[4]; A[3] = carry; A[2] = A[3] * P4[3]; A[1] = A[2] * P4[2]; A[0] = A[1] * P4[1]; carry = A[0] * P4[0];
+#pragma unroll
+                    for (int g = 0; g < 4; ++g) { const float off = hh == 0 ? A[g] * r1[g] : A[g];
+                        w[4 * g + 3] *= off; w[4 * g + 2] *= s[4 * g + 3] * off; w[4 * g + 1] *= s[4 * g + 2] * off; w[4 * g] *= s[4 * g + 1] * off; }
+                } else {
+                    float rm = p[0];
+#pragma unroll
+                    for (int r = 1; r < 16; ++r) rm = fmaxf(rm, p[r]);
+                    { float hi; const float lo = swap_lo(rm, hi); rm = fmaxf(lo, hi); }
+                    const float mn = fmaxf(mrun, rm), alpha = __builtin_amdgcn_exp2f(mrun - mn); mrun = mn;
+                    float sum = 0.f;
+#pragma unroll
+                    for (int r = 0; r < 16; ++r) { w[r] = __builtin_amdgcn_exp2f(p[r] - mn); sum += w[r]; }
+                    { float hi; const float lo = swap_lo(sum, hi); sum = lo + hi; }
+                    lrun = lrun * alpha + sum;
+#pragma unroll
+                    for (int r = 0; r < 16; ++r) { o0[r] *= alpha; o1[r] *= alpha; }
+                }
+#pragma unroll
+                for (int s2 = 0; s2 < 2; ++s2) {
+                    v4u wp; wp.x = pg8::cvt_pk_bf16(w[8 * s2 + 0], w[8 * s2 + 1]); wp.y = pg8::cvt_pk_bf16(w[8 * s2 + 2], w[8 * s2 + 3]); wp.z = pg8::cvt_pk_bf16(w[8 * s2 + 4], w[8 * s2 + 5]); wp.w = pg8::cvt_pk_bf16(w[8 * s2 + 6], w[8 * s2 + 7]);
+                    const bf16x8 wf = __builtin_bit_cast(bf16x8, wp);
+                    { const s16x4 lo = vtr(vp + voff0 + (16 * s2) * 128), hi = vtr(vp + voff0 + (16 * s2 + 8) * 128);
+                      o0 = __builtin_amdgcn_mfma_f32_32x32x16_bf16((bf16x8){lo[0], lo[1], lo[2], lo[3], hi[0], hi[1], hi[2], hi[3]}, wf, o0, 0, 0, 0); }
+                    { const s16x4 lo = vtr(vp + voff1 + (16 * s2) * 128), hi = vtr(vp + voff1 + (16 * s2 + 8) * 128);
+                      o1 = __builtin_amdgcn_mfma_f32_32x32x16_bf16((bf16x8){lo[0], lo[1], lo[2], lo[3], hi[0], hi[1], hi[2], hi[3]}, wf, o1, 0, 0, 0); }
+                }
+              }
             }
-#pragma unroll
-            for (int s2 = 0; s2 < 2; ++s2) {
-                v4u wp; wp.x = pg8::cvt_pk_bf16(w[8 * s2 + 0], w[8 * s2 + 1]); wp.y = pg8::cvt_pk_bf16(w[8 * s2 + 2], w[8 * s2 + 3]); wp.z = pg8::cvt_pk_bf16(w[8 * s2 + 4], w[8 * s2 + 5]); wp.w = pg8::cvt_pk_bf16(w[8 * s2 + 6], w[8 * s2 + 7]);
-                const bf16x8 wf = __builtin_bit_cast(bf16x8, wp);
-#pragma unroll
-                for (int db = 0; db < 2; ++db) {
-                    const s16x4 lo = vtr(vp + (16 * s2) * 128 + db * 64), hi = vtr(vp + (16 * s2 + 8) * 128 + db * 64);
-                    const bf16x8 vf = (bf16x8){lo[0], lo[1], lo[2], lo[3], hi[0], hi[1], hi[2], hi[3]};
-                    if (db == 0) o0 = __builtin_amdgcn_mfma_f32_32x32x16_bf16(vf, wf, o0, 0, 0, 0); else o1 = __builtin_amdgcn_mfma_f32_32x32x16_bf16(vf, wf, o1, 0, 0, 0);
-                }
-            }
+            if (SB) done = done || (kt <= 0) || __all(carry == 0.f);
+            else done = done || (kt <= 0) || (j >= 4);
+            if (lane == 0) flg[(gs & 1) * 8 + wid] = done ? 1 : 0;
+            if (j < DEPTH) ATT_STEPBAR(ATT_N_EARLY); else ATT_STEPBAR(ATT_N_LATE);
+            const unsigned long long fl = *(volatile LAS unsigned long long*)(F.lds + X_FLG + (gs & 1) * 8);
+            ++gs;
+            if (fl == 0x0101010101010101ull) { if (MK_ATT_EXTRA == 0 || extra >= MK_ATT_EXTRA) break; ++extra; }
         }
-        if (SB) done = done || (kt <= 0) || __all(carry == 0.f);
-        else done = done || (kt <= 0) || (j >= 4);
-        if (pf) *(LAS v4u*)(ring + ldst + (xt % NSLOT) * KB) = pre1;
-        if (lane == 0) flg[(j & 1) * 8 + wid] = done ? 1u : 0u;
+        jprev = j;
+        if (!SB) { const float il = 1.f / lrun;
+#pragma unroll
+            for (int r = 0; r < 16; ++r) { o0[r] *= il; o1[r] *= il; } }
+        { float ss = 0.f;
+#pragma unroll
+          for (int r = 0; r < 16; ++r) ss += o0[r] * o0[r] + o1[r] * o1[r];
+          float hi; const float lo = swap_lo(ss, hi); ss = lo + hi;
+          sbase[q0] = ss; }
+        for (int rep = 0; rep < MK_ATT_DUPST; ++rep)
+#pragma unroll
+        for (int m = 0; m < 4; ++m) {
+            float a[8];
+#pragma unroll
+            for (int e = 0; e < 4; ++e) { a[e] = (m < 2) ? o0[8 * m + e] : o1[8 * (m - 2) + e]; a[4 + e] = (m < 2) ? o0[8 * m + 4 + e] : o1[8 * (m - 2) + 4 + e]; }
+            a[0] *= bf_lo(zz[m].x); a[1] *= bf_hi(zz[m].x); a[2] *= bf_lo(zz[m].y); a[3] *= bf_hi(zz[m].y);
+            a[4] *= bf_lo(zz[m].z); a[5] *= bf_hi(zz[m].z); a[6] *= bf_lo(zz[m].w); a[7] *= bf_hi(zz[m].w);
+            v4u ow; ow.x = pg8::cvt_pk_bf16(a[0], a[1]); ow.y = pg8::cvt_pk_bf16(a[2], a[3]); ow.z = pg8::cvt_pk_bf16(a[4], a[5]); ow.w = pg8::cvt_pk_bf16(a[6], a[7]);
+            *(GAS v4u*)(abase + (size_t)q0 * 2048 + m * 256) = ow;
+        }
+        if (j < DEPTH) VM_WAIT();
+        ATT_PIN(qn, zn);
+    }
+    VM_WAIT();
+}
+
+__device__ __forceinline__ void phase(Frame& F) {
+    for (int v = F.vcu; v < 256; v += F.G) {
+        stream<true>(F, v >> 4, v & 15);
         __syncthreads();
-        unsigned alld = 1u;
-#pragma unroll
-        for (int i = 0; i < 8; ++i) alld &= flg[(j & 1) * 8 + i];
-        if (alld) break;
-    }
-    if (!SB) { const float il = 1.f / lrun;
-#pragma unroll
-        for (int r = 0; r < 16; ++r) { o0[r] *= il; o1[r] *= il; } }
-    { float ss = 0.f;
-#pragma unroll
-      for (int r = 0; r < 16; ++r) ss += o0[r] * o0[r] + o1[r] * o1[r];
-      float hi; const float lo = swap_lo(ss, hi); ss = lo + hi;
-      if (hh == 0) F.SSQ1[(size_t)(q0w + r32) * 32 + (SB ? 0 : 16) + head] = ss; }
-    LAS unsigned char* stg = ring + wid * STG_WAVE;
-#pragma unroll
-    for (int g = 0; g < 4; ++g) {
-        *(LAS f32x4*)(stg + r32 * STG_PITCH + (8 * g + 4 * hh) * 4) = (f32x4){o0[4 * g], o0[4 * g + 1], o0[4 * g + 2], o0[4 * g + 3]};
-        *(LAS f32x4*)(stg + r32 * STG_PITCH + (32 + 8 * g + 4 * hh) * 4) = (f32x4){o1[4 * g], o1[4 * g + 1], o1[4 * g + 2], o1[4 * g + 3]};
-    }
-    LDS_WAIT(); asm volatile("" ::: "memory");
-    const float* gn = SB ? F.gn_sb : F.gn_sw;
-#pragma unroll
-    for (int k = 0; k < 4; ++k) {
-        const int piece = lane + 64 * k, row = piece >> 3, ch = piece & 7;
-        const f32x4 a = *(const LAS f32x4*)(stg + row * STG_PITCH + ch * 32), b = *(const LAS f32x4*)(stg + row * STG_PITCH + ch * 32 + 16);
-        const v4u zz = *(const GAS v4u*)(F.PROJ + (size_t)(q0w + row) * NP + zcol + ch * 8);
-        const f32x4 g0 = *(const GAS f32x4*)(gn + head * HD + ch * 8), g1 = *(const GAS f32x4*)(gn + head * HD + ch * 8 + 4);
-        float z[8] = {bf_lo(zz.x), bf_hi(zz.x), bf_lo(zz.y), bf_hi(zz.y), bf_lo(zz.z), bf_hi(zz.z), bf_lo(zz.w), bf_hi(zz.w)};
-        float ov[8] = {a.x * g0.x, a.y * g0.y, a.z * g0.z, a.w * g0.w, b.x * g1.x, b.y * g1.y, b.z * g1.z, b.w * g1.w};
-#pragma unroll
-        for (int i = 0; i < 8; ++i) ov[i] *= z[i] * __builtin_amdgcn_rcpf(1.f + __builtin_amdgcn_exp2f(-z[i] * LOG2E));
-        v4u ow; ow.x = pg8::cvt_pk_bf16(ov[0], ov[1]); ow.y = pg8::cvt_pk_bf16(ov[2], ov[3]); ow.z = pg8::cvt_pk_bf16(ov[4], ov[5]); ow.w = pg8::cvt_pk_bf16(ov[6], ov[7]);
-        *(GAS v4u*)(F.A2 + (size_t)(q0w + row) * DM + (SB ? 0 : 1024) + head * HD + ch * 8) = ow;
-    }
-    __syncthreads();
-}
-
-__device__ __forceinline__ void phase(Frame& F) {
-    for (int u = F.vcu; u < 2048; u += F.G) {
-        if (u < 1024) unit<true>(F, u >> 6, u & 63);
-        else unit<false>(F, (u - 1024) >> 6, u & 63);
+        stream<false>(F, v >> 4, v & 15);
+        __syncthreads();
     }
 }
 }
@@ -547,7 +627,7 @@
     F.ctl = (gu32*)(ws + WS_CTL);
     F.x = args.in[0]; F.w_in = args.in[1]; F.w_out = args.in[2]; F.g_pre = args.in[3]; F.g_post = args.in[4]; F.gn_sb = args.in[5]; F.gn_sw = args.in[6]; F.sinks = args.in[7]; F.rel_bias = args.in[8];
     F.out = args.out;
-    F.WinT = (bf16*)(ws + WS_WIN); F.WoutT = (bf16*)(ws + WS_WOUT); F.XN = (bf16*)(ws + WS_XN); F.A2 = (bf16*)(ws + WS_A2); F.PROJ = (bf16*)(ws + WS_PROJ); F.Y = (bf16*)(ws + WS_Y);
+    F.WinT = (bf16*)(ws + WS_WIN); F.WoutT = (bf16*)(ws + WS_WOUT); F.XN = (bf16*)(ws + WS_XN); F.A2 = (bf16*)(ws + WS_A2); F.KV = (bf16*)(ws + WS_KV); F.QB = (bf16*)(ws + WS_QB); F.ZB = (bf16*)(ws + WS_ZB); F.Y = (bf16*)(ws + WS_Y);
     F.SSQ1 = (float*)(ws + WS_SSQ1); F.SSQ2 = (float*)(ws + WS_SSQ2);
     for (int u = F.tid; u < (TAB_OFF - LDSCTL_OFF) / 4; u += NWAVES * 64) ((LAS unsigned*)(F.lds + LDSCTL_OFF))[u] = 0u;
     __syncthreads();
@@ -558,35 +638,37 @@
 #define IN(k) (lo <= (k) && (k) < hi)
 #define BOTH(k) (IN(k) && IN((k) + 1))
 
-    if (IN(0)) { p0_prologue(F); if (BOTH(0)) GRID_BAR(0); }
+    if (IN(0)) { p0_prologue(F); if (MK_REPEAT == 0) p0_prologue(F); if (BOTH(0)) GRID_BAR(0); }
 
     if (IN(1)) {
         pg8::Gemm g{F.XN, F.WinT, M, NP, DM}; pg8::StaticOrder S; S.init(M, NP, F.G, (int)blockIdx.x);
-        pg8::EpiProj E{F.PROJ, NP, QSCALE};
+        pg8::EpiProj E{F.KV, F.QB, F.ZB, QSCALE};
         pg8::gemm_phase<pg8::EpiProj, pg8::StaticOrder, true, true>(F.lds + RING_OFF, g, S, E);
+        if (MK_REPEAT == 1) pg8::gemm_phase<pg8::EpiProj, pg8::StaticOrder, true, true>(F.lds + RING_OFF, g, S, E);
         if (BOTH(1)) GRID_BAR(1);
     }
 
-    if (IN(2)) { att::phase(F); if (BOTH(2)) GRID_BAR(2); }
+    if (IN(2)) { att::phase(F); if (MK_REPEAT == 2) att::phase(F); if (BOTH(2)) GRID_BAR(2); }
 
     if (IN(3)) {
         pg8::StaticOrder S; S.init(M, DM, F.G, (int)blockIdx.x);
         LAS f32x2* tab = (LAS f32x2*)(F.lds + TAB_OFF);
         { const int ui = F.tid >> 8, row = F.tid & 255; pg8::Unit u;
-          if (S.next(ui, u)) { const GAS f32x4* sp = (const GAS f32x4*)(F.SSQ1 + (size_t)(u.pm * 256 + row) * 32);
+          if (S.next(ui, u)) { const GAS float* sp = (const GAS float*)(F.SSQ1 + (size_t)(u.pm * 256 + row));
               float a = 0.f, b = 0.f;
 #pragma unroll
-              for (int i = 0; i < 4; ++i) { const f32x4 v = sp[i], w = sp[4 + i]; a += (v.x + v.y) + (v.z + v.w); b += (w.x + w.y) + (w.z + w.w); }
+              for (int i = 0; i < 16; ++i) { a += sp[(size_t)i * M]; b += sp[(size_t)(16 + i) * M]; }
               const float rsb = 1.f / sqrtf(a * (1.f / 1024.f) + RMS_EPS), rsw = 1.f / sqrtf(b * (1.f / 1024.f) + RMS_EPS);
               tab[ui * 256 + row] = (f32x2){rsb / rsw, rsw}; } }
         __syncthreads();
         pg8::Gemm g{F.A2, F.WoutT, M, DM, DM};
         pg8::EpiY E{F.Y, DM, F.SSQ2, (const LAS pg8::EpiY::f32x2v*)tab};
         pg8::gemm_phase<pg8::EpiY, pg8::StaticOrder, true, true>(F.lds + RING_OFF, g, S, E);
+        if (MK_REPEAT == 3) pg8::gemm_phase<pg8::EpiY, pg8::StaticOrder, true, true>(F.lds + RING_OFF, g, S, E);
         if (BOTH(3)) GRID_BAR(3);
     }
 
-    if (IN(4)) { p4_final(F); }
+    if (IN(4)) { p4_final(F); if (MK_REPEAT == 4) p4_final(F); }
 #undef IN
 #undef BOTH
 }
```

After: 700.9 us. -6.6%, faster.
